# Optimization experiments

Hardware: AMD Instinct MI355X
Metric: run time of the kernel (lower is better)

## Reference

```python
"""One inference step of a one-layer hybrid decoder (parallel head groups: RG-LRU + multi-scale causal pooling, then a gated ConvFFN), run for a prompt group and a sample group that share the same weights.

Inputs:
  x_prompt        (BATCH, SEQ, D_MODEL)        new sequences, positions 0..SEQ-1
  x_sample        (DEC_BATCH, DEC_SEQ, D_MODEL) new tokens at positions PAST_LEN..PAST_LEN+DEC_SEQ-1
  state_lru_conv  (DEPTH, DEC_BATCH, LRU_CONV-1, D_LRU)   last 3 pre-conv rows of the RG-LRU branch
  state_lru_h     (DEPTH, DEC_BATCH, D_LRU)               RG-LRU hidden state
  state_pool      (DEPTH, DEC_BATCH, POOL_BUF, D_POOL)    last 15 pooling-input rows
  state_ffn_conv  (DEPTH, DEC_BATCH, FFN_CONV-1, 2*D_FF)  last 2 up-projected ConvFFN rows
  weights (leading DEPTH axis) and final_g (D_MODEL,)

Returns the tuple
  (y_prompt      (BATCH, SEQ, D_MODEL),
   y_sample      (DEC_BATCH, DEC_SEQ, D_MODEL),
   p_lru_conv    (DEPTH, BATCH, LRU_CONV-1, D_LRU),
   p_lru_h       (DEPTH, BATCH, D_LRU),
   p_pool        (DEPTH, BATCH, POOL_BUF, D_POOL),
   p_ffn_conv    (DEPTH, BATCH, FFN_CONV-1, 2*D_FF),
   s_lru_conv    (DEPTH, DEC_BATCH, LRU_CONV-1, D_LRU),
   s_lru_h       (DEPTH, DEC_BATCH, D_LRU),
   s_pool        (DEPTH, DEC_BATCH, POOL_BUF, D_POOL),
   s_ffn_conv    (DEPTH, DEC_BATCH, FFN_CONV-1, 2*D_FF))
"""
import jax, jax.numpy as jnp
from jax import lax

D_MODEL = 1024
BATCH = 8
SEQ = 2048
DEPTH = 1
DEC_BATCH = 128
DEC_SEQ = 8
PAST_LEN = 16384

D_MIX = D_MODEL
D_LRU = D_MIX // 2
D_POOL = D_MIX - D_LRU
N_LRU_HEADS = 8
LRU_HEAD_DIM = D_LRU // N_LRU_HEADS
LRU_CONV = 4
LRU_C = 8.0
POOL_WINDOWS = (2, 4, 8, 16)
N_POOL_GROUPS = len(POOL_WINDOWS)
POOL_GROUP_DIM = D_POOL // N_POOL_GROUPS
POOL_BUF = max(POOL_WINDOWS) - 1
D_IN = 2 * D_LRU + D_POOL
D_FF = 3 * D_MODEL
FFN_CONV = 3
EPS = 1e-6


def rmsnorm(x, g):
    xf = x.astype(jnp.float32)
    y = xf * lax.rsqrt(jnp.mean(xf * xf, axis=-1, keepdims=True) + EPS)
    return (y * g.astype(jnp.float32)).astype(x.dtype)


def causal_dwconv(x, buf, w, b):
    k = w.shape[0]
    s = x.shape[1]
    xp = jnp.concatenate([buf.astype(x.dtype), x], axis=1)
    y = xp[:, 0:s] * w[0]
    for j in range(1, k):
        y = y + xp[:, j:j + s] * w[j]
    y = y + b
    new_buf = xp[:, xp.shape[1] - (k - 1):]
    return y, new_buf.astype(buf.dtype)


def rg_lru(x, h0, wa, ba, wx, bx, lam):
    bsz, s, _ = x.shape
    xh = x.reshape(bsz, s, N_LRU_HEADS, LRU_HEAD_DIM)
    r = jax.nn.sigmoid(jnp.einsum('bshi,hij->bshj', xh, wa).reshape(bsz, s, D_LRU) + ba)
    i = jax.nn.sigmoid(jnp.einsum('bshi,hij->bshj', xh, wx).reshape(bsz, s, D_LRU) + bx)
    log_a = -LRU_C * r.astype(jnp.float32) * jax.nn.softplus(-lam.astype(jnp.float32))
    a = jnp.exp(log_a)
    mult = jnp.sqrt(-jnp.expm1(2.0 * log_a))
    bterm = mult * (i * x).astype(jnp.float32)
    bterm = bterm.at[:, 0].add(a[:, 0] * h0.astype(jnp.float32))

    def combine(left, right):
        al, bl = left
        ar, br = right
        return al * ar, ar * bl + br

    _, h = lax.associative_scan(combine, (a, bterm), axis=1)
    return h.astype(x.dtype), h[:, -1].astype(h0.dtype)


def pool_mixer(x, buf, wg, scale, start):
    bsz, s, _ = x.shape
    xp = jnp.concatenate([buf.astype(x.dtype), x], axis=1).astype(jnp.float32)
    cs = jnp.concatenate([jnp.zeros((bsz, 1, D_POOL), jnp.float32), jnp.cumsum(xp, axis=1)], axis=1)
    pos = start + jnp.arange(s)
    xt = xp[:, POOL_BUF:]
    outs = []
    for g, w in enumerate(POOL_WINDOWS):
        c0, c1 = g * POOL_GROUP_DIM, (g + 1) * POOL_GROUP_DIM
        hi = cs[:, POOL_BUF + 1:POOL_BUF + 1 + s, c0:c1]
        lo = cs[:, POOL_BUF + 1 - w:POOL_BUF + 1 - w + s, c0:c1]
        cnt = jnp.minimum(w, pos + 1).astype(jnp.float32)[None, :, None]
        outs.append((hi - lo) / cnt - xt[:, :, c0:c1])
    pooled = jnp.stack(outs, axis=2)
    y = jnp.einsum('bsgi,gij->bsgj', pooled, wg.astype(jnp.float32)).reshape(bsz, s, D_POOL)
    y = y * scale.astype(jnp.float32)
    new_buf = xp[:, xp.shape[1] - POOL_BUF:]
    return y.astype(x.dtype), new_buf.astype(buf.dtype)


def layer(x, lru_buf, h0, pool_buf, ffn_buf, start,
          norm1_g, w_in, lru_conv_w, lru_conv_b, lru_wa, lru_ba, lru_wx, lru_bx, lru_lambda,
          pool_w, pool_scale, w_out, norm2_g, ffn_up, ffn_conv_w, ffn_conv_b, ffn_down):
    h = rmsnorm(x, norm1_g)
    z = jnp.einsum('bsd,de->bse', h, w_in)
    zx = z[..., :D_LRU]
    zg = z[..., D_LRU:2 * D_LRU]
    zp = z[..., 2 * D_LRU:]
    xc, new_lru_buf = causal_dwconv(zx, lru_buf, lru_conv_w, lru_conv_b)
    hl, h_last = rg_lru(xc, h0, lru_wa, lru_ba, lru_wx, lru_bx, lru_lambda)
    lru_out = hl * jax.nn.gelu(zg)
    pool_out, new_pool_buf = pool_mixer(zp, pool_buf, pool_w, pool_scale, start)
    mixed = jnp.concatenate([lru_out, pool_out], axis=-1)
    x = x + jnp.einsum('bse,ed->bsd', mixed, w_out)
    h2 = rmsnorm(x, norm2_g)
    u = jnp.einsum('bsd,df->bsf', h2, ffn_up)
    uc, new_ffn_buf = causal_dwconv(u, ffn_buf, ffn_conv_w, ffn_conv_b)
    gate = uc[..., :D_FF]
    val = uc[..., D_FF:]
    x = x + jnp.einsum('bsf,fd->bsd', jax.nn.gelu(gate) * val, ffn_down)
    return x, new_lru_buf, h_last, new_pool_buf, new_ffn_buf


def setup_inputs(seed: int = 0) -> dict:
    key = jax.random.key(seed)
    ks = jax.random.split(key, 24)
    f32 = jnp.float32
    nrm = lambda k, shape, sc: jax.random.normal(k, shape, f32) * sc
    a0 = jax.random.uniform(ks[13], (DEPTH, D_LRU), f32, minval=0.9, maxval=0.999)
    return {
        "x_prompt": nrm(ks[0], (BATCH, SEQ, D_MODEL), 1.0),
        "x_sample": nrm(ks[1], (DEC_BATCH, DEC_SEQ, D_MODEL), 1.0),
        "state_lru_conv": nrm(ks[2], (DEPTH, DEC_BATCH, LRU_CONV - 1, D_LRU), 1.0),
        "state_lru_h": nrm(ks[3], (DEPTH, DEC_BATCH, D_LRU), 0.5),
        "state_pool": nrm(ks[4], (DEPTH, DEC_BATCH, POOL_BUF, D_POOL), 1.0),
        "state_ffn_conv": nrm(ks[5], (DEPTH, DEC_BATCH, FFN_CONV - 1, 2 * D_FF), 1.0),
        "norm1_g": 1.0 + nrm(ks[6], (DEPTH, D_MODEL), 0.05),
        "w_in": nrm(ks[7], (DEPTH, D_MODEL, D_IN), D_MODEL ** -0.5),
        "lru_conv_w": nrm(ks[8], (DEPTH, LRU_CONV, D_LRU), LRU_CONV ** -0.5),
        "lru_conv_b": nrm(ks[9], (DEPTH, D_LRU), 0.01),
        "lru_wa": nrm(ks[10], (DEPTH, N_LRU_HEADS, LRU_HEAD_DIM, LRU_HEAD_DIM), LRU_HEAD_DIM ** -0.5),
        "lru_ba": nrm(ks[11], (DEPTH, D_LRU), 0.01),
        "lru_wx": nrm(ks[12], (DEPTH, N_LRU_HEADS, LRU_HEAD_DIM, LRU_HEAD_DIM), LRU_HEAD_DIM ** -0.5),
        "lru_bx": nrm(ks[14], (DEPTH, D_LRU), 0.01),
        "lru_lambda": jnp.log(a0) - jnp.log1p(-a0),
        "pool_w": nrm(ks[15], (DEPTH, N_POOL_GROUPS, POOL_GROUP_DIM, POOL_GROUP_DIM), POOL_GROUP_DIM ** -0.5),
        "pool_scale": 0.5 + nrm(ks[16], (DEPTH, D_POOL), 0.05),
        "w_out": nrm(ks[17], (DEPTH, D_MIX, D_MODEL), D_MIX ** -0.5),
        "norm2_g": 1.0 + nrm(ks[18], (DEPTH, D_MODEL), 0.05),
        "ffn_up": nrm(ks[19], (DEPTH, D_MODEL, 2 * D_FF), D_MODEL ** -0.5),
        "ffn_conv_w": nrm(ks[20], (DEPTH, FFN_CONV, 2 * D_FF), FFN_CONV ** -0.5),
        "ffn_conv_b": nrm(ks[21], (DEPTH, 2 * D_FF), 0.01),
        "ffn_down": nrm(ks[22], (DEPTH, D_FF, D_MODEL), D_FF ** -0.5),
        "final_g": 1.0 + nrm(ks[23], (D_MODEL,), 0.05),
    }


def reference(x_prompt, x_sample, state_lru_conv, state_lru_h, state_pool, state_ffn_conv,
              norm1_g, w_in, lru_conv_w, lru_conv_b, lru_wa, lru_ba, lru_wx, lru_bx, lru_lambda,
              pool_w, pool_scale, w_out, norm2_g, ffn_up, ffn_conv_w, ffn_conv_b, ffn_down, final_g):
    dt = x_prompt.dtype
    xp, xs = x_prompt, x_sample
    p_lc, p_h, p_pb, p_fb = [], [], [], []
    s_lc, s_h, s_pb, s_fb = [], [], [], []
    for l in range(DEPTH):
        params = (norm1_g[l], w_in[l], lru_conv_w[l], lru_conv_b[l], lru_wa[l], lru_ba[l],
                  lru_wx[l], lru_bx[l], lru_lambda[l], pool_w[l], pool_scale[l], w_out[l],
                  norm2_g[l], ffn_up[l], ffn_conv_w[l], ffn_conv_b[l], ffn_down[l])
        xp, a1, a2, a3, a4 = layer(
            xp,
            jnp.zeros((BATCH, LRU_CONV - 1, D_LRU), dt),
            jnp.zeros((BATCH, D_LRU), dt),
            jnp.zeros((BATCH, POOL_BUF, D_POOL), dt),
            jnp.zeros((BATCH, FFN_CONV - 1, 2 * D_FF), dt),
            0, *params)
        p_lc.append(a1); p_h.append(a2); p_pb.append(a3); p_fb.append(a4)
        xs, b1, b2, b3, b4 = layer(
            xs, state_lru_conv[l], state_lru_h[l], state_pool[l], state_ffn_conv[l],
            PAST_LEN, *params)
        s_lc.append(b1); s_h.append(b2); s_pb.append(b3); s_fb.append(b4)
    y_prompt = rmsnorm(xp, final_g)
    y_sample = rmsnorm(xs, final_g)
    return (y_prompt, y_sample,
            jnp.stack(p_lc), jnp.stack(p_h), jnp.stack(p_pb), jnp.stack(p_fb),
            jnp.stack(s_lc), jnp.stack(s_h), jnp.stack(s_pb), jnp.stack(s_fb))
```

## Files before the change

### kernel.hip

```cpp
#include <hip/hip_runtime.h>
#include <hip/hip_cooperative_groups.h>
#include <cstdio>
#include <cstdint>
namespace cg = cooperative_groups;

#ifndef REP_MASK
#define REP_MASK 0
#endif
#ifndef MK_N_LAUNCHES
#define MK_N_LAUNCHES 1
#endif

#define LAS __attribute__((address_space(3)))
typedef unsigned short bf16_t;
typedef short bf16x8 __attribute__((ext_vector_type(8)));
typedef float f32x4 __attribute__((ext_vector_type(4)));
typedef float f32x2 __attribute__((ext_vector_type(2)));
typedef unsigned u32x4 __attribute__((ext_vector_type(4)));
typedef unsigned u32x2 __attribute__((ext_vector_type(2)));

constexpr int MP = 16384, MS = 1024, M = MP + MS, D = 1024, DIN = 1536, DL = 512, FF = 3072, FF2 = 6144;
constexpr int ZROWS = MP + 128 * 32;
constexpr int NBLK = 1024 + 128;
constexpr float EPS = 1e-6f;

constexpr size_t O_Y = 0, O_PLC = 17825792, O_PH = 17838080, O_PPOOL = 17842176, O_PFFN = 17903616,
                 O_SLC = 18001920, O_SH = 18198528, O_SPOOL = 18264064, O_SFFN = 19247104;

constexpr size_t MiB = 1u << 20;
constexpr size_t WS_WI = 1 * MiB, WS_WO = 4 * MiB, WS_WU = 6 * MiB, WS_WD = 18 * MiB;
constexpr size_t WS_WA = 24 * MiB, WS_WX = WS_WA + 65536, WS_PW = WS_WX + 65536;
constexpr size_t WS_RS1 = 25 * MiB, WS_RSS2 = WS_RS1 + 131072;
constexpr size_t WS_EDGE = 27 * MiB;
constexpr size_t WS_XB = 34 * MiB;
constexpr size_t WS_MIX = 68 * MiB;
constexpr size_t WS_Z = 102 * MiB;
constexpr size_t WS_HL = 162 * MiB, WS_PP = 202 * MiB;
constexpr size_t WS_ACT = 102 * MiB;
constexpr size_t WS_END = 242 * MiB;

constexpr int LDS_BYTES = 147456 + 256;
constexpr int LDS_MISC = 147456;
constexpr int LDS_X = 131072;

__device__ __forceinline__ unsigned cvt_pk_bf16(float lo, float hi) { unsigned r; asm volatile("v_cvt_pk_bf16_f32 %0, %1, %2" : "=v"(r) : "v"(lo), "v"(hi)); return r; }
__device__ __forceinline__ float bf_lo(unsigned u) { return __builtin_bit_cast(float, u << 16); }
__device__ __forceinline__ float bf_hi(unsigned u) { return __builtin_bit_cast(float, u & 0xffff0000u); }
__device__ __forceinline__ float bf_one(bf16_t u) { return __builtin_bit_cast(float, (unsigned)u << 16); }
__device__ __forceinline__ float wave_sum(float v) {
#pragma unroll
    for (int o = 1; o < 64; o <<= 1) v += __shfl_xor(v, o);
    return v;
}
#define DPP_SHR(n) (0x110 + (n))
#define DPP_ROR(n) (0x120 + (n))
template <int CTRL> __device__ __forceinline__ unsigned dppu(unsigned old, unsigned src) { return (unsigned)__builtin_amdgcn_update_dpp((int)old, (int)src, CTRL, 0xf, 0xf, false); }
template <int CTRL> __device__ __forceinline__ float dppf(float old, float src) {
    return __builtin_bit_cast(float, __builtin_amdgcn_update_dpp(__builtin_bit_cast(int, old), __builtin_bit_cast(int, src), CTRL, 0xf, 0xf, false));
}
template <int Dd> __device__ __forceinline__ unsigned shiftu(unsigned prev, unsigned cur) { return dppu<DPP_SHR(Dd)>(dppu<DPP_ROR(Dd)>(0u, prev), cur); }
template <int Dd> __device__ __forceinline__ float shiftf(float prev, float cur) { return dppf<DPP_SHR(Dd)>(dppf<DPP_ROR(Dd)>(0.f, prev), cur); }

__device__ __forceinline__ float sigmoidf_(float x) { return __builtin_amdgcn_rcpf(1.0f + __builtin_amdgcn_exp2f(-1.4426950409f * x)); }
__device__ __forceinline__ float gelu_tanh(float x) {
    const float k = -2.302208198f;
    const float p = x * (k + (k * 0.044715f) * (x * x));
    return x * __builtin_amdgcn_rcpf(1.0f + __builtin_amdgcn_exp2f(p));
}

namespace pg8 {
constexpr int BM = 256, BK = 64, HALF = 128, HTB = HALF * BK * 2, STAGE_BYTES = 8 * HTB, NXCD = 8, WGM = 8;
__host__ __device__ __forceinline__ int lds_byte(int r, int c) { const int st = (r >> 4) * 2 + (c >> 5), rr = r & 15, cc = c & 31, ob = rr * 64 + cc * 2; return st * 1024 + (ob ^ (((ob >> 9) & 1) << 5)); }
__host__ __device__ __forceinline__ void stage_rc(int b, int& R, int& C) { const int st = b / 1024, sb = b % 1024, swz = sb ^ (((sb >> 9) & 1) << 5); R = (st >> 1) * 16 + swz / 64; C = (st & 1) * 32 + (swz % 64) / 2; }
__host__ __device__ __forceinline__ int perm32(int rho) { const int n = rho >> 4, i = rho & 15; return 8 * (i >> 2) + 4 * n + (i & 3); }

struct Unit { int pm, pn; };
struct Gemm { const bf16_t* A; const bf16_t* Bt; int M, N, K; };

struct StaticOrder {
    int nM, nN, nwg, G, c;
    __host__ __device__ void init(int M_, int N_, int G_, int c_) { nM = M_ / BM; nN = N_ / BM; nwg = nM * nN; G = G_; c = c_; }
    __host__ __device__ bool next(int i, Unit& u) const {
        const long L = (long)i * G + c; if (L >= nwg) return false;
        int wgid = (int)L; { const int q = nwg / NXCD, r = nwg % NXCD, xcd = wgid % NXCD, off = wgid / NXCD; wgid = (xcd < r ? xcd * (q + 1) : r * (q + 1) + (xcd - r) * q) + off; }
        const int nig = WGM * nN, gid = wgid / nig, fm = gid * WGM, gsz = (nM - fm) < WGM ? (nM - fm) : WGM;
        u.pm = fm + ((wgid % nig) % gsz); u.pn = (wgid % nig) / gsz; return true;
    }
    __device__ __forceinline__ void a_ready(const Unit&) const {}
    __device__ __forceinline__ void done(const Unit&) const {}
};

template <class Epi, class Sched, bool ALIGN_EPI = false, bool SP2 = false>
__device__ __forceinline__ void gemm_phase(LAS unsigned char* lds, const Gemm g, const Sched& S, const Epi& E) {
    const int tid = threadIdx.x, wid = __builtin_amdgcn_readfirstlane(tid >> 6), lane = tid & 63, wr = wid >> 2, wc = wid & 3, fr = lane & 15, fq = lane >> 4;
    const int K = g.K, nt = K / BK;
    unsigned voffA[2], voffB[2];
#pragma unroll
    for (int i = 0; i < 2; ++i) { int R, C; stage_rc(tid * 16 + i * 8192, R, C); const int Rb = Epi::PERM ? ((R & ~31) + perm32(R & 31)) : R;
        voffA[i] = (unsigned)(R * K + C) * 2u; voffB[i] = (unsigned)(Rb * K + C) * 2u; }
    const size_t kstep = (size_t)(BK * 2);
    const size_t hstep = (size_t)HALF * K * 2;
    const size_t tstep = 2 * hstep;
    const unsigned ldsw = (unsigned)wid * 1024u;
    const int aoff = lds_byte(wr * 64 + fr, fq * 8), boff = lds_byte(wc * 32 + fr, fq * 8);
#define PG8_SA(b, h) (((b) * 2 + (h)) * HTB)
#define PG8_SB(b, h) ((4 + (b) * 2 + (h)) * HTB)
#define PG8_STAGE(bufoff, gbase, voff) do { _Pragma("unroll") for (int _i = 0; _i < 2; ++_i) \
        __builtin_amdgcn_global_load_lds((const unsigned*)((const char*)(gbase) + (voff)[_i]), (LAS unsigned*)(lds + (bufoff) + ldsw + _i * 8192), 16, 0, 0); } while (0)
#define PG8_LDA(dst, b, h) do { _Pragma("unroll") for (int m = 0; m < 4; ++m) _Pragma("unroll") for (int k = 0; k < 2; ++k) dst[m][k] = *(const LAS bf16x8*)(lds + PG8_SA(b, h) + aoff + m * 2048 + k * 1024); } while (0)
#define PG8_LDB(dst, b, h) do { _Pragma("unroll") for (int n = 0; n < 2; ++n) _Pragma("unroll") for (int k = 0; k < 2; ++k) dst[n][k] = *(const LAS bf16x8*)(lds + PG8_SB(b, h) + boff + n * 2048 + k * 1024); } while (0)
#define PG8_MMA(ai, bj, At, Bt) do { __builtin_amdgcn_s_setprio(1); _Pragma("unroll") for (int m = 0; m < 4; ++m) _Pragma("unroll") for (int n = 0; n < 2; ++n) _Pragma("unroll") for (int k = 0; k < 2; ++k) \
        acc[ai][bj][m][n] = __builtin_amdgcn_mfma_f32_16x16x32_bf16(Bt[n][k], At[m][k], acc[ai][bj][m][n], 0, 0, 0); __builtin_amdgcn_s_setprio(0); } while (0)
#define PG8_WAIT_V(n) asm volatile("s_waitcnt vmcnt(" #n ")" ::: "memory")
#define PG8_WAIT_L(n) asm volatile("s_waitcnt lgkmcnt(" #n ")" ::: "memory")
#define PG8_BAR __builtin_amdgcn_s_barrier()
#define PG8_SCHED __builtin_amdgcn_sched_barrier(0)
    Unit cur, nxt; int ui = 0;
    if (!S.next(0, cur)) return;
    f32x4 acc[2][2][4][2];
#pragma unroll
    for (int a = 0; a < 2; ++a)
#pragma unroll
        for (int b = 0; b < 2; ++b)
#pragma unroll
            for (int m = 0; m < 4; ++m)
#pragma unroll
                for (int n = 0; n < 2; ++n) acc[a][b][m][n] = (f32x4){0.f, 0.f, 0.f, 0.f};
    bf16x8 At[4][2], B0[2][2], B1[2][2];
    const char* cA = (const char*)g.A + (size_t)cur.pm * tstep; const char* cB = (const char*)g.Bt + (size_t)cur.pn * tstep;
    S.a_ready(cur);
    if constexpr (SP2) {
        PG8_STAGE(PG8_SB(0, 0), cB, voffB); PG8_STAGE(PG8_SB(0, 1), cB + hstep, voffB); PG8_STAGE(PG8_SA(0, 0), cA, voffA); PG8_STAGE(PG8_SA(0, 1), cA + hstep, voffA);
        if (wr == 1) PG8_BAR;
        PG8_WAIT_V(2); PG8_BAR;
        PG8_STAGE(PG8_SB(1, 0), cB + kstep, voffB); PG8_STAGE(PG8_SA(1, 0), cA + kstep, voffA); PG8_STAGE(PG8_SB(1, 1), cB + hstep + kstep, voffB);
        PG8_WAIT_V(6); PG8_BAR;
    } else {
        PG8_STAGE(PG8_SB(0, 0), cB, voffB); PG8_STAGE(PG8_SA(0, 0), cA, voffA); PG8_STAGE(PG8_SB(0, 1), cB + hstep, voffB); PG8_STAGE(PG8_SA(0, 1), cA + hstep, voffA);
        if (wr == 1) PG8_BAR;
        PG8_WAIT_V(4); PG8_BAR;
        PG8_STAGE(PG8_SB(1, 0), cB + kstep, voffB); PG8_STAGE(PG8_SA(1, 0), cA + kstep, voffA); PG8_STAGE(PG8_SB(1, 1), cB + hstep + kstep, voffB);
        PG8_WAIT_V(6); PG8_BAR;
    }
    for (;;) {
        const bool has_next = S.next(ui + 1, nxt);
        const char* nA = has_next ? (const char*)g.A + (size_t)nxt.pm * tstep : cA; const char* nB = has_next ? (const char*)g.Bt + (size_t)nxt.pn * tstep : cB;
        for (int t = 0; t < nt; t += 2) {
            const bool last = (t == nt - 2);
            const char* a1 = cA + (size_t)(t + 1) * kstep;
            const char* a2 = last ? nA : cA + (size_t)(t + 2) * kstep; const char* b2 = last ? nB : cB + (size_t)(t + 2) * kstep;
            const char* a3 = a2 + kstep; const char* b3 = b2 + kstep;
            if (last && has_next) S.a_ready(nxt);
            if constexpr (SP2) {
            PG8_LDB(B0, 0, 0); PG8_LDB(B1, 0, 1); PG8_SCHED; PG8_LDA(At, 0, 0); PG8_STAGE(PG8_SA(1, 1), a1 + hstep, voffA);
            PG8_WAIT_V(8); PG8_WAIT_L(0); PG8_BAR; PG8_MMA(0, 0, At, B0); PG8_MMA(0, 1, At, B1); PG8_BAR; PG8_SCHED;
            PG8_LDA(At, 0, 1); PG8_STAGE(PG8_SB(0, 0), b2, voffB); PG8_STAGE(PG8_SB(0, 1), b2 + hstep, voffB); PG8_STAGE(PG8_SA(0, 0), a2, voffA);
            PG8_WAIT_V(8); PG8_WAIT_L(0); PG8_BAR; PG8_MMA(1, 0, At, B0); PG8_MMA(1, 1, At, B1); PG8_BAR; PG8_SCHED;
            PG8_LDB(B0, 1, 0); PG8_LDB(B1, 1, 1); PG8_SCHED; PG8_LDA(At, 1, 0); PG8_STAGE(PG8_SA(0, 1), a2 + hstep, voffA);
            PG8_WAIT_V(8); PG8_WAIT_L(0); PG8_BAR; PG8_MMA(0, 0, At, B0); PG8_MMA(0, 1, At, B1); PG8_BAR; PG8_SCHED;
            PG8_LDA(At, 1, 1); PG8_STAGE(PG8_SB(1, 0), b3, voffB); PG8_STAGE(PG8_SB(1, 1), b3 + hstep, voffB); PG8_STAGE(PG8_SA(1, 0), a3, voffA);
            PG8_WAIT_V(8); PG8_WAIT_L(0); PG8_BAR; PG8_MMA(1, 0, At, B0); PG8_MMA(1, 1, At, B1); PG8_BAR; PG8_SCHED;
            } else {
            PG8_LDB(B0, 0, 0); PG8_SCHED; PG8_LDA(At, 0, 0); PG8_STAGE(PG8_SA(1, 1), a1 + hstep, voffA);
            PG8_WAIT_L(8); PG8_BAR; PG8_WAIT_L(0); PG8_MMA(0, 0, At, B0); PG8_BAR; PG8_SCHED;
            PG8_LDB(B1, 0, 1); PG8_STAGE(PG8_SB(0, 0), b2, voffB);
            PG8_BAR; PG8_WAIT_L(0); PG8_MMA(0, 1, At, B1); PG8_BAR;
            PG8_LDA(At, 0, 1); PG8_STAGE(PG8_SA(0, 0), a2, voffA);
            PG8_BAR; PG8_WAIT_L(0); PG8_MMA(1, 0, At, B0); PG8_BAR; PG8_SCHED;
            PG8_STAGE(PG8_SB(0, 1), b2 + hstep, voffB);
            PG8_WAIT_V(6); PG8_BAR; PG8_MMA(1, 1, At, B1); PG8_BAR;
            PG8_LDB(B0, 1, 0); PG8_SCHED; PG8_LDA(At, 1, 0); PG8_STAGE(PG8_SA(0, 1), a2 + hstep, voffA);
            PG8_WAIT_L(8); PG8_BAR; PG8_WAIT_L(0); PG8_MMA(0, 0, At, B0); PG8_BAR; PG8_SCHED;
            PG8_LDB(B1, 1, 1); PG8_STAGE(PG8_SB(1, 0), b3, voffB);
            PG8_BAR; PG8_WAIT_L(0); PG8_MMA(0, 1, At, B1); PG8_BAR;
            PG8_LDA(At, 1, 1); PG8_STAGE(PG8_SA(1, 0), a3, voffA);
            PG8_BAR; PG8_WAIT_L(0); PG8_MMA(1, 0, At, B0); PG8_BAR; PG8_SCHED;
            PG8_STAGE(PG8_SB(1, 1), b3 + hstep, voffB);
            PG8_WAIT_V(6); PG8_BAR; PG8_MMA(1, 1, At, B1); PG8_BAR;
            }
        }
        if constexpr (ALIGN_EPI) { if (wr == 0) PG8_BAR; }
        E(acc, cur, wr, wc, fr, fq); S.done(cur);
        if (!has_next) break;
#pragma unroll
        for (int a = 0; a < 2; ++a)
#pragma unroll
            for (int b = 0; b < 2; ++b)
#pragma unroll
                for (int m = 0; m < 4; ++m)
#pragma unroll
                    for (int n = 0; n < 2; ++n) acc[a][b][m][n] = (f32x4){0.f, 0.f, 0.f, 0.f};
        cur = nxt; cA = nA; cB = nB; ++ui;
        if constexpr (ALIGN_EPI) { if (wr == 1) PG8_BAR; }
    }
    PG8_WAIT_V(0);
    if constexpr (!ALIGN_EPI) { if (wr == 0) PG8_BAR; }
    PG8_BAR;
#undef PG8_SA
#undef PG8_SB
#undef PG8_STAGE
#undef PG8_LDA
#undef PG8_LDB
#undef PG8_MMA
#undef PG8_WAIT_V
#undef PG8_WAIT_L
#undef PG8_BAR
#undef PG8_SCHED
}
}
using pg8::Unit;

struct EpiZ {
    static constexpr bool PERM = true;
    bf16_t* Z; const float* rs1;
    __device__ __forceinline__ void operator()(const f32x4 (&acc)[2][2][4][2], const Unit& u, int wr, int wc, int fr, int fq) const {
        const int row0 = u.pm * 256 + wr * 64 + fr, col0 = u.pn * 256 + wc * 32 + 8 * fq;
#pragma unroll
        for (int ai = 0; ai < 2; ++ai)
#pragma unroll
            for (int m = 0; m < 4; ++m) {
                const int row = row0 + ai * 128 + m * 16; const float s = rs1[row];
                const int orow = row < MP ? row : MP + ((row - MP) >> 3) * 32 + 24 + (row & 7);
                bf16_t* rowp = Z + (size_t)orow * DIN + col0;
#pragma unroll
                for (int bj = 0; bj < 2; ++bj) { const f32x4 v0 = acc[ai][bj][m][0] * s, v1 = acc[ai][bj][m][1] * s;
                    u32x4 w; w.x = cvt_pk_bf16(v0[0], v0[1]); w.y = cvt_pk_bf16(v0[2], v0[3]); w.z = cvt_pk_bf16(v1[0], v1[1]); w.w = cvt_pk_bf16(v1[2], v1[3]);
                    *(u32x4*)(rowp + bj * 128) = w; }
            }
    }
};
struct EpiX1 {
    static constexpr bool PERM = true;
    const float* xp; const float* xs; float* y; bf16_t* X1B; float* rss2;
    __device__ __forceinline__ void operator()(const f32x4 (&acc)[2][2][4][2], const Unit& u, int wr, int wc, int fr, int fq) const {
        const int row0 = u.pm * 256 + wr * 64 + fr, col0 = u.pn * 256 + wc * 32 + 8 * fq;
#pragma unroll
        for (int ai = 0; ai < 2; ++ai)
#pragma unroll
            for (int m = 0; m < 4; ++m) {
                const int row = row0 + ai * 128 + m * 16;
                const float* xr = (row < MP ? xp + (size_t)row * D : xs + (size_t)(row - MP) * D) + col0;
                float* yr = y + (size_t)row * D + col0; bf16_t* br = X1B + (size_t)row * D + col0; float ss = 0.f;
#pragma unroll
                for (int bj = 0; bj < 2; ++bj) { const f32x4 v0 = acc[ai][bj][m][0] + *(const f32x4*)(xr + bj * 128), v1 = acc[ai][bj][m][1] + *(const f32x4*)(xr + bj * 128 + 4);
                    *(f32x4*)(yr + bj * 128) = v0; *(f32x4*)(yr + bj * 128 + 4) = v1;
                    u32x4 w; w.x = cvt_pk_bf16(v0[0], v0[1]); w.y = cvt_pk_bf16(v0[2], v0[3]); w.z = cvt_pk_bf16(v1[0], v1[1]); w.w = cvt_pk_bf16(v1[2], v1[3]);
                    *(u32x4*)(br + bj * 128) = w;
                    ss += (v0[0] * v0[0] + v0[1] * v0[1]) + (v0[2] * v0[2] + v0[3] * v0[3]) + (v1[0] * v1[0] + v1[1] * v1[1]) + (v1[2] * v1[2] + v1[3] * v1[3]); }
                ss += __shfl_xor(ss, 16); ss += __shfl_xor(ss, 32);
                if (fq == 0) rss2[(size_t)row * 16 + u.pn * 4 + wc] = ss;
            }
    }
};
struct EpiX2 {
    static constexpr bool PERM = true;
    float* y;
    __device__ __forceinline__ void operator()(const f32x4 (&acc)[2][2][4][2], const Unit& u, int wr, int wc, int fr, int fq) const {
        const int row0 = u.pm * 256 + wr * 64 + fr, col0 = u.pn * 256 + wc * 32 + 8 * fq;
#pragma unroll
        for (int ai = 0; ai < 2; ++ai)
#pragma unroll
            for (int m = 0; m < 4; ++m) {
                float* yr = y + (size_t)(row0 + ai * 128 + m * 16) * D + col0;
#pragma unroll
                for (int bj = 0; bj < 2; ++bj) { const f32x4 v0 = acc[ai][bj][m][0] + *(const f32x4*)(yr + bj * 128), v1 = acc[ai][bj][m][1] + *(const f32x4*)(yr + bj * 128 + 4);
                    *(f32x4*)(yr + bj * 128) = v0; *(f32x4*)(yr + bj * 128 + 4) = v1; }
            }
    }
};
struct EpiFfn {
    static constexpr bool PERM = true;
    bf16_t* ACT; const float* rss2; const float* cw; const float* cb; const float* stf; float* edge; float* outp; float* outs; LAS unsigned char* lx;
    template <bool SAMPLE>
    __device__ __forceinline__ void body(f32x4 (&acc)[2][2][4][2], const Unit& u, int, int, int, int) const {
        LAS float* RS = (LAS float*)lx; LAS float* XCH = RS + 256;
        int tid = threadIdx.x; asm volatile("" : "+v"(tid));
        const int wid = __builtin_amdgcn_readfirstlane(tid >> 6), wr = wid >> 2, wc = wid & 3, fr = tid & 15, fq = (tid >> 4) & 3;
        { const int row = tid >> 1, half = tid & 1; const f32x4* p = (const f32x4*)(rss2 + (size_t)(u.pm * 256 + row) * 16 + half * 8);
          const f32x4 a = p[0], b = p[1]; float s = ((a[0] + a[1]) + (a[2] + a[3])) + ((b[0] + b[1]) + (b[2] + b[3]));
          s += __shfl_xor(s, 1);
          if (!half) RS[row] = rsqrtf(s * (1.0f / D) + EPS); }
        asm volatile("s_waitcnt lgkmcnt(0)" ::: "memory"); __builtin_amdgcn_s_barrier(); asm volatile("" ::: "memory");
        const int cw0 = wc * 32 + 8 * fq;
        const LAS float* rsw = RS + wr * 64 + fr;
        if (!SAMPLE) {
            if (fr >= 14) {
#pragma unroll
                for (int ai = 0; ai < 2; ++ai) { const int seg = 2 * ai + wr; const float s = rsw[ai * 128 + 48];
                    if (seg < 3) {
#pragma unroll
                        for (int bj = 0; bj < 2; ++bj)
#pragma unroll
                            for (int n = 0; n < 2; ++n) *(LAS f32x4*)(XCH + (seg * 2 + (fr - 14)) * 256 + bj * 128 + cw0 + 4 * n) = acc[ai][bj][3][n] * s; } }
            }
            if (wr == 0 && fr < 2) { float* e = edge + ((size_t)u.pm * 4 + fr) * FF2 + u.pn * 128 + cw0; const float s = rsw[0];
#pragma unroll
                for (int bj = 0; bj < 2; ++bj)
#pragma unroll
                    for (int n = 0; n < 2; ++n) *(f32x4*)(e + bj * FF + 4 * n) = acc[0][bj][0][n] * s; }
            if (wr == 1 && fr >= 14) { float* e = edge + ((size_t)u.pm * 4 + 2 + (fr - 14)) * FF2 + u.pn * 128 + cw0; const float s = rsw[128 + 48];
#pragma unroll
                for (int bj = 0; bj < 2; ++bj)
#pragma unroll
                    for (int n = 0; n < 2; ++n) *(f32x4*)(e + bj * FF + 4 * n) = acc[1][bj][3][n] * s;
                if ((u.pm & 7) == 7) { float* o = outp + ((size_t)(u.pm >> 3) * 2 + (fr - 14)) * FF2 + u.pn * 128 + cw0;
#pragma unroll
                    for (int bj = 0; bj < 2; ++bj)
#pragma unroll
                        for (int n = 0; n < 2; ++n) *(f32x4*)(o + bj * FF + 4 * n) = acc[1][bj][3][n] * s; } }
        } else {
            if ((fr & 7) >= 6) {
#pragma unroll
                for (int ai = 0; ai < 2; ++ai)
#pragma unroll
                    for (int m = 0; m < 4; ++m) { const int b = ((u.pm - 64) * 256 + ai * 128 + wr * 64 + m * 16 + fr) >> 3; const float s = rsw[ai * 128 + m * 16];
                        float* o = outs + ((size_t)b * 2 + ((fr & 7) - 6)) * FF2 + u.pn * 128 + cw0;
#pragma unroll
                        for (int bj = 0; bj < 2; ++bj)
#pragma unroll
                            for (int n = 0; n < 2; ++n) *(f32x4*)(o + bj * FF + 4 * n) = acc[ai][bj][m][n] * s; }
            }
        }
        asm volatile("s_waitcnt lgkmcnt(0)" ::: "memory"); __builtin_amdgcn_s_barrier(); asm volatile("" ::: "memory");
        unsigned keep[2][2][2][4];
#pragma unroll
        for (int n = 0; n < 2; ++n)
#pragma unroll
        for (int jp = 0; jp < 2; ++jp) {
            __builtin_amdgcn_sched_barrier(0);
            const int c0 = cw0 + 4 * n + 2 * jp, gcol = u.pn * 128 + c0, vcol = FF + gcol;
            const f32x2 wg0 = *(const f32x2*)(cw + gcol), wg1 = *(const f32x2*)(cw + FF2 + gcol), wg2 = *(const f32x2*)(cw + 2 * FF2 + gcol), bg = *(const f32x2*)(cb + gcol);
            const f32x2 wv0 = *(const f32x2*)(cw + vcol), wv1 = *(const f32x2*)(cw + FF2 + vcol), wv2 = *(const f32x2*)(cw + 2 * FF2 + vcol), bv = *(const f32x2*)(cb + vcol);
            f32x2 p1g, p2g, p1v, p2v;
#pragma unroll
            for (int ai = 0; ai < 2; ++ai) {
                if (!SAMPLE) {
                    const int seg = 2 * ai + wr;
                    if (seg == 0) { p1g = p2g = p1v = p2v = (f32x2){0.f, 0.f}; }
                    else { const LAS float* xb = XCH + (seg - 1) * 512 + c0;
                        p1g = *(const LAS f32x2*)(xb + 256); p2g = *(const LAS f32x2*)(xb + (fr & 1) * 256);
                        p1v = *(const LAS f32x2*)(xb + 256 + 128); p2v = *(const LAS f32x2*)(xb + (fr & 1) * 256 + 128); }
                }
#pragma unroll
                for (int m = 0; m < 4; ++m) {
                    const float s = rsw[ai * 128 + m * 16];
                    const f32x2 g = (f32x2){acc[ai][0][m][n][2 * jp], acc[ai][0][m][n][2 * jp + 1]} * s, v = (f32x2){acc[ai][1][m][n][2 * jp], acc[ai][1][m][n][2 * jp + 1]} * s;
                    f32x2 g1, g2, v1, v2;
                    if (!SAMPLE) {
#pragma unroll
                        for (int j = 0; j < 2; ++j) { g1[j] = dppf<DPP_SHR(1)>(p1g[j], g[j]); g2[j] = dppf<DPP_SHR(2)>(p2g[j], g[j]);
                            v1[j] = dppf<DPP_SHR(1)>(p1v[j], v[j]); v2[j] = dppf<DPP_SHR(2)>(p2v[j], v[j]); }
#pragma unroll
                        for (int j = 0; j < 2; ++j) { p1g[j] = dppf<DPP_ROR(1)>(0.f, g[j]); p2g[j] = dppf<DPP_ROR(2)>(0.f, g[j]);
                            p1v[j] = dppf<DPP_ROR(1)>(0.f, v[j]); p2v[j] = dppf<DPP_ROR(2)>(0.f, v[j]); }
                    } else {
                        const int b = ((u.pm - 64) * 256 + ai * 128 + wr * 64 + m * 16 + fr) >> 3, sq = fr & 7;
#pragma unroll
                        for (int j = 0; j < 2; ++j) { g1[j] = dppf<DPP_SHR(1)>(0.f, g[j]); g2[j] = dppf<DPP_SHR(2)>(0.f, g[j]);
                            v1[j] = dppf<DPP_SHR(1)>(0.f, v[j]); v2[j] = dppf<DPP_SHR(2)>(0.f, v[j]); }
                        if (sq < 2) { const float* sp = stf + ((size_t)b * 2 + sq) * FF2; g2 = *(const f32x2*)(sp + gcol); v2 = *(const f32x2*)(sp + vcol);
                            if (sq == 0) { g1 = *(const f32x2*)(sp + FF2 + gcol); v1 = *(const f32x2*)(sp + FF2 + vcol); } }
                    }
                    const f32x2 ug = bg + wg0 * g2 + wg1 * g1 + wg2 * g, uv = bv + wv0 * v2 + wv1 * v1 + wv2 * v;
                    keep[n][jp][ai][m] = cvt_pk_bf16(gelu_tanh(ug[0]) * uv[0], gelu_tanh(ug[1]) * uv[1]);
                }
            }
        }
        __builtin_amdgcn_sched_barrier(0);
#pragma unroll
        for (int ai = 0; ai < 2; ++ai)
#pragma unroll
            for (int m = 0; m < 4; ++m)
                *(u32x4*)(ACT + (size_t)(u.pm * 256 + ai * 128 + wr * 64 + m * 16 + fr) * FF + u.pn * 128 + cw0) = (u32x4){keep[0][0][ai][m], keep[0][1][ai][m], keep[1][0][ai][m], keep[1][1][ai][m]};
    }
    __device__ __forceinline__ void operator()(f32x4 (&acc)[2][2][4][2], const Unit& u, int wr, int wc, int fr, int fq) const {
        if (u.pm >= 64) body<true>(acc, u, wr, wc, fr, fq); else body<false>(acc, u, wr, wc, fr, fq);
    }
};

struct Args { const float* in[24]; float* out; unsigned char* ws; int ph_lo, ph_hi; };
enum { I_XP = 0, I_XS, I_SLC, I_SH, I_SPOOL, I_SFFN, I_G1, I_WIN, I_LCW, I_LCB, I_WA, I_BA, I_WX, I_BX, I_LAM, I_PW, I_PSC, I_WOUT, I_G2, I_UP, I_FCW, I_FCB, I_DOWN, I_GF };

__device__ __forceinline__ void p0_transpose_item(const float* W, int K, int N, bf16_t* WT, const float* kscale, bool up_map, LAS float* scr, int item, int lane) {
    const int nblk = N / 32, kb = item / nblk, nb = item % nblk, k0 = 64 * kb, n0 = 32 * nb;
    int drow0 = n0;
    if (up_map) { const int bj = n0 / FF, f = n0 % FF; drow0 = 256 * (f >> 7) + 128 * bj + (f & 127); }
#pragma unroll 8
    for (int i = 0; i < 32; ++i) { const int kk = 2 * i + (lane >> 5); float v = W[(size_t)(k0 + kk) * N + n0 + (lane & 31)]; if (kscale) v *= kscale[k0 + kk]; scr[kk * 33 + (lane & 31)] = v; }
    asm volatile("s_waitcnt lgkmcnt(0)" ::: "memory");
    const int c = lane & 7;
#pragma unroll
    for (int j = 0; j < 4; ++j) { const int n = (lane >> 3) + 8 * j; const LAS float* s = scr + (8 * c) * 33 + n;
        u32x4 o; o.x = cvt_pk_bf16(s[0 * 33], s[1 * 33]); o.y = cvt_pk_bf16(s[2 * 33], s[3 * 33]); o.z = cvt_pk_bf16(s[4 * 33], s[5 * 33]); o.w = cvt_pk_bf16(s[6 * 33], s[7 * 33]);
        *(u32x4*)(WT + (size_t)(drow0 + n) * K + k0 + 8 * c) = o; }
    asm volatile("s_waitcnt lgkmcnt(0)" ::: "memory");
}

struct MixCtx { const bf16_t* Z; float* HL; float* PP; bf16_t* MIX; const float* pscale; };

__device__ __forceinline__ void blk_desc(int blk, int& zrow0, bool& hasprev, int& segmask) {
    if (blk < 1024) { zrow0 = blk * 16; hasprev = (blk & 127) != 0; segmask = 15; }
    else { zrow0 = MP + (blk - 1024) * 32 + 16; hasprev = true; segmask = 7; }
}

__device__ __forceinline__ void lru_item(const MixCtx& C, int h, int blk, const bf16x8 (&WA)[4][2], const bf16x8 (&WX)[4][2], const LAS float* KC, int lane) {
    const int r = lane & 15, q = lane >> 4;
    int zrow0, segmask; bool hasprev; blk_desc(blk, zrow0, hasprev, segmask);
    const bf16_t* zp = C.Z + (size_t)(zrow0 + r) * DIN + h * 64 + q * 8;
    u32x4 zc[2], zq[2];
    zc[0] = *(const u32x4*)zp; zc[1] = *(const u32x4*)(zp + 32);
    zq[0] = zq[1] = (u32x4){0u, 0u, 0u, 0u};
    if (hasprev) { zq[0] = *(const u32x4*)(zp - 16 * DIN); zq[1] = *(const u32x4*)(zp - 16 * DIN + 32); }
    float xc[2][8]; bf16x8 Bf[2];
#pragma unroll
    for (int kb = 0; kb < 2; ++kb) {
        const LAS float* kc = KC + kb * 32 + q * 8;
        f32x4 w[4][2], bb[2];
#pragma unroll
        for (int t = 0; t < 4; ++t) { w[t][0] = *(const LAS f32x4*)(kc + t * 64); w[t][1] = *(const LAS f32x4*)(kc + t * 64 + 4); }
        bb[0] = *(const LAS f32x4*)(kc + 256); bb[1] = *(const LAS f32x4*)(kc + 260);
#pragma unroll
        for (int i2 = 0; i2 < 4; ++i2) {
            const unsigned c0 = zc[kb][i2], pv = zq[kb][i2];
            const unsigned s1 = shiftu<1>(pv, c0), s2 = shiftu<2>(pv, c0), s3 = shiftu<3>(pv, c0);
            const int e = 2 * i2, hh = e >> 2, ee = e & 3;
            xc[kb][e]     = bb[hh][ee]     + w[3][hh][ee]     * bf_lo(c0) + w[2][hh][ee]     * bf_lo(s1) + w[1][hh][ee]     * bf_lo(s2) + w[0][hh][ee]     * bf_lo(s3);
            xc[kb][e + 1] = bb[hh][ee + 1] + w[3][hh][ee + 1] * bf_hi(c0) + w[2][hh][ee + 1] * bf_hi(s1) + w[1][hh][ee + 1] * bf_hi(s2) + w[0][hh][ee + 1] * bf_hi(s3);
        }
        u32x4 pk; pk.x = cvt_pk_bf16(xc[kb][0], xc[kb][1]); pk.y = cvt_pk_bf16(xc[kb][2], xc[kb][3]); pk.z = cvt_pk_bf16(xc[kb][4], xc[kb][5]); pk.w = cvt_pk_bf16(xc[kb][6], xc[kb][7]);
        Bf[kb] = __builtin_bit_cast(bf16x8, pk);
    }
    const bool m1 = (r & segmask) < 1, m2 = (r & segmask) < 2, m4 = (r & segmask) < 4, m8 = (r & segmask) < 8;
#pragma unroll
    for (int n = 0; n < 4; ++n) {
        const int kb = n >> 1, half = n & 1;
        f32x4 R = {0.f, 0.f, 0.f, 0.f}, I = {0.f, 0.f, 0.f, 0.f};
        R = __builtin_amdgcn_mfma_f32_16x16x32_bf16(WA[n][0], Bf[0], R, 0, 0, 0); R = __builtin_amdgcn_mfma_f32_16x16x32_bf16(WA[n][1], Bf[1], R, 0, 0, 0);
        I = __builtin_amdgcn_mfma_f32_16x16x32_bf16(WX[n][0], Bf[0], I, 0, 0, 0); I = __builtin_amdgcn_mfma_f32_16x16x32_bf16(WX[n][1], Bf[1], I, 0, 0, 0);
        const LAS float* kc = KC + kb * 32 + q * 8 + half * 4;
        const f32x4 ba = *(const LAS f32x4*)(kc + 320), bx = *(const LAS f32x4*)(kc + 384), sp = *(const LAS f32x4*)(kc + 448);
        f32x4 a, b;
#pragma unroll
        for (int j = 0; j < 4; ++j) {
            const float rg = sigmoidf_(R[j] + ba[j]), ig = sigmoidf_(I[j] + bx[j]);
            const float la = -8.0f * rg * sp[j];
            a[j] = __builtin_amdgcn_exp2f(1.4426950409f * la);
            const float x2 = 2.0f * la;
            const float mm = x2 > -0.125f ? -x2 * (1.0f + x2 * (0.5f + x2 * (0.16666667f + x2 * (0.041666667f + x2 * 0.0083333333f)))) : 1.0f - a[j] * a[j];
            b[j] = sqrtf(mm) * ig * xc[kb][half * 4 + j];
        }
#define SCAN_STEP(Dd, MSK) _Pragma("unroll") for (int j = 0; j < 4; ++j) { float ap = dppf<DPP_SHR(Dd)>(1.0f, a[j]), bp = dppf<DPP_SHR(Dd)>(0.0f, b[j]); \
            if (MSK) { ap = 1.0f; bp = 0.0f; } b[j] = a[j] * bp + b[j]; a[j] = a[j] * ap; }
        SCAN_STEP(1, m1) SCAN_STEP(2, m2) SCAN_STEP(4, m4) SCAN_STEP(8, m8)
#undef SCAN_STEP
        const size_t o = (size_t)(zrow0 + r) * DL + h * 64 + kb * 32 + q * 8 + half * 4;
        *(f32x4*)(C.PP + o) = a; *(f32x4*)(C.HL + o) = b;
    }
}

__device__ __forceinline__ void pool_item(const MixCtx& C, int g, int blk, const LAS unsigned char* PWL, int lane) {
    const int r = lane & 15, q = lane >> 4;
    int zrow0, segmask; bool hasprev; blk_desc(blk, zrow0, hasprev, segmask);
    const bool prompt = blk < 1024;
    const int orow = prompt ? zrow0 + r : MP + (blk - 1024) * 8 + (r - 8);
    const bool valid = prompt || r >= 8;
    const int w = 2 << g;
    int cnt = w; if (prompt) { const int t1 = ((zrow0 + r) & 2047) + 1; cnt = t1 < w ? t1 : w; }
    const float inv = 1.0f / (float)cnt;
    const bf16_t* zp = C.Z + (size_t)(zrow0 + r) * DIN + 1024 + g * 128 + q * 8;
    bf16x8 Bf[4];
#pragma unroll
    for (int ks = 0; ks < 4; ++ks) {
        const u32x4 c = *(const u32x4*)(zp + ks * 32);
        u32x4 p = {0u, 0u, 0u, 0u}; if (hasprev) p = *(const u32x4*)(zp + ks * 32 - 16 * DIN);
        float pl[8];
#pragma unroll
        for (int e = 0; e < 8; ++e) {
            const float x = (e & 1) ? bf_hi(c[e >> 1]) : bf_lo(c[e >> 1]);
            float PS = (e & 1) ? bf_hi(p[e >> 1]) : bf_lo(p[e >> 1]);
            float S = x;
            S += shiftf<1>(PS, S);
            if (g >= 1) { PS += dppf<DPP_SHR(1)>(0.f, PS); S += shiftf<2>(PS, S); }
            if (g >= 2) { PS += dppf<DPP_SHR(2)>(0.f, PS); S += shiftf<4>(PS, S); }
            if (g >= 3) { PS += dppf<DPP_SHR(4)>(0.f, PS); S += shiftf<8>(PS, S); }
            pl[e] = S * inv - x;
        }
        u32x4 pk; pk.x = cvt_pk_bf16(pl[0], pl[1]); pk.y = cvt_pk_bf16(pl[2], pl[3]); pk.z = cvt_pk_bf16(pl[4], pl[5]); pk.w = cvt_pk_bf16(pl[6], pl[7]);
        Bf[ks] = __builtin_bit_cast(bf16x8, pk);
    }
#pragma unroll
    for (int m2 = 0; m2 < 4; ++m2) {
        f32x4 y[2];
#pragma unroll
        for (int half = 0; half < 2; ++half) {
            const int out = m2 * 32 + (r >> 2) * 8 + half * 4 + (r & 3);
            const LAS unsigned char* wrow = PWL + (g * 128 + out) * 256;
            f32x4 Dv = {0.f, 0.f, 0.f, 0.f};
#pragma unroll
            for (int ks = 0; ks < 4; ++ks) { const bf16x8 A = *(const LAS bf16x8*)(wrow + (((ks * 4 + q) ^ r) << 4)); Dv = __builtin_amdgcn_mfma_f32_16x16x32_bf16(A, Bf[ks], Dv, 0, 0, 0); }
            const f32x4 sc = *(const f32x4*)(C.pscale + g * 128 + m2 * 32 + q * 8 + half * 4);
            y[half] = Dv * sc;
        }
        if (valid) { u32x4 pk; pk.x = cvt_pk_bf16(y[0][0], y[0][1]); pk.y = cvt_pk_bf16(y[0][2], y[0][3]); pk.z = cvt_pk_bf16(y[1][0], y[1][1]); pk.w = cvt_pk_bf16(y[1][2], y[1][3]);
            *(u32x4*)(C.MIX + (size_t)orow * D + 512 + g * 128 + m2 * 32 + q * 8) = pk; }
    }
}

#define XB_TMO      128
#define XB_XCNT(j)  (256  + 64 * (j))
#define XB_XSUB(j)  (1280 + 64 * (j))
#define XB_XGEN(j)  (2304 + 64 * (j))
#define XB_TOP      3328
#define XB_TOPGEN   3392
#define XCD_BAR_WORDS 3456
#define XB_SPIN_CAP (1u << 22)
__device__ __forceinline__ unsigned xb_ld(unsigned* p)              { return __hip_atomic_load(p, __ATOMIC_RELAXED, __HIP_MEMORY_SCOPE_AGENT); }
__device__ __forceinline__ unsigned xb_add(unsigned* p, unsigned v) { return __hip_atomic_fetch_add(p, v, __ATOMIC_RELAXED, __HIP_MEMORY_SCOPE_AGENT); }
__device__ __forceinline__ unsigned xb_xcc_id() { return (unsigned)__builtin_amdgcn_s_getreg((3 << 11) | 20) & 0xFu; }
#define XB_SPIN(cond, bar) do { unsigned _sp = 0; while (cond) { __builtin_amdgcn_s_sleep(1); \
    if ((++_sp & 255u) == 0u) { if (xb_ld(&(bar)[XB_TMO])) break; if (_sp > XB_SPIN_CAP) { atomicAdd(&(bar)[XB_TMO], 1u); break; } } } } while (0)
struct XcdBarrier { unsigned* bar; unsigned x; volatile LAS unsigned* st; };
__device__ __forceinline__ XcdBarrier xcd_barrier_post(unsigned* bar, volatile LAS unsigned* st) {
    XcdBarrier b; b.bar = bar; b.x = xb_xcc_id(); b.st = st;
    if (threadIdx.x == 0) (void)xb_add(&bar[XB_XCNT(b.x)], 1u);
    return b;
}
__device__ __forceinline__ void xcd_barrier_complete(unsigned* bar, unsigned x, unsigned& nloc, unsigned& nx) {
    const unsigned G = gridDim.x * gridDim.y * gridDim.z;
    unsigned sum, cnt, mine, sp = 0u;
    for (;;) {
        sum = 0u; cnt = 0u; mine = 0u;
#pragma unroll
        for (unsigned j = 0; j < 16; ++j) { const unsigned c = xb_ld(&bar[XB_XCNT(j)]); sum += c; cnt += (c > 0u) ? 1u : 0u; mine = (j == x) ? c : mine; }
        if (sum == G) break;
        __builtin_amdgcn_s_sleep(1);
        if ((++sp & 255u) == 0u) { if (xb_ld(&bar[XB_TMO])) break; if (sp > XB_SPIN_CAP) { atomicAdd(&bar[XB_TMO], 1u); break; } }
    }
    nloc = mine > 0u ? mine : 1u; nx = cnt > 0u ? cnt : 1u;
}
__device__ __forceinline__ void xcd_barrier(const XcdBarrier& b) {
    asm volatile("s_waitcnt vmcnt(0)" ::: "memory");
    __syncthreads();
    if (threadIdx.x == 0) {
        unsigned* bar = b.bar;
        __builtin_amdgcn_s_waitcnt(0);
        unsigned nloc = b.st[0], nx = b.st[1];
        if (nloc == 0u) { xcd_barrier_complete(bar, b.x, nloc, nx); b.st[0] = nloc; b.st[1] = nx; }
        const unsigned old = xb_add(&bar[XB_XSUB(b.x)], 1u);
        const unsigned gen = old / nloc;
        if (old + 1u == (gen + 1u) * nloc) {
            __builtin_amdgcn_fence(__ATOMIC_RELEASE, "agent");
            asm volatile("s_waitcnt vmcnt(0)" ::: "memory");
            const unsigned og = xb_add(&bar[XB_TOP], 1u);
            const unsigned tg = og / nx;
            if (og + 1u == (tg + 1u) * nx) xb_add(&bar[XB_TOPGEN], 1u);
            else XB_SPIN(xb_ld(&bar[XB_TOPGEN]) == tg, bar);
            __builtin_amdgcn_fence(__ATOMIC_ACQUIRE, "agent");
            xb_add(&bar[XB_XGEN(b.x)], 1u);
            asm volatile("s_waitcnt vmcnt(0)" ::: "memory");
        } else {
            XB_SPIN(xb_ld(&bar[XB_XGEN(b.x)]) == gen, bar);
            __builtin_amdgcn_fence(__ATOMIC_ACQUIRE, "agent");
            asm volatile("s_waitcnt vmcnt(0)" ::: "memory");
        }
    }
    __syncthreads();
}

__global__ void __launch_bounds__(512, 2) fwd_kernel(Args args) {
    extern __shared__ __attribute__((aligned(16))) unsigned char lds_raw[];
    LAS unsigned char* lds = (LAS unsigned char*)lds_raw;
    cg::grid_group grid = cg::this_grid();
    const int G = gridDim.x, NGW = G * 8, NGT = G * 512;
#define TID_SETUP int tid = threadIdx.x; asm volatile("" : "+v"(tid)); const int lane = tid & 63, wave = __builtin_amdgcn_readfirstlane(tid >> 6), gw = blockIdx.x * 8 + wave, gt = blockIdx.x * 512 + tid; (void)lane; (void)gw; (void)gt;
    unsigned char* ws = args.ws; float* out = args.out;
    bf16_t* Wi_t = (bf16_t*)(ws + WS_WI); bf16_t* Wo_t = (bf16_t*)(ws + WS_WO); bf16_t* Wu_t = (bf16_t*)(ws + WS_WU); bf16_t* Wd_t = (bf16_t*)(ws + WS_WD);
    bf16_t* WA_t = (bf16_t*)(ws + WS_WA); bf16_t* WX_t = (bf16_t*)(ws + WS_WX); bf16_t* PW_t = (bf16_t*)(ws + WS_PW);
    float* rs1 = (float*)(ws + WS_RS1); float* rss2 = (float*)(ws + WS_RSS2); float* edge = (float*)(ws + WS_EDGE);
    bf16_t* XB = (bf16_t*)(ws + WS_XB); bf16_t* MIX = (bf16_t*)(ws + WS_MIX); bf16_t* Z = (bf16_t*)(ws + WS_Z);
    float* HL = (float*)(ws + WS_HL); float* PP = (float*)(ws + WS_PP); bf16_t* ACT = (bf16_t*)(ws + WS_ACT);
    const int lo = args.ph_lo, hi = args.ph_hi;
#define IN(k) (lo <= (k) && (k) < hi)
#define REPS(k) ((((REP_MASK) >> (k)) & 1) + 1)
#define SEAM(k) do { if (IN(k) && IN((k) + 1)) xcd_barrier(bar); } while (0)
    for (int u_ = threadIdx.x; u_ < 64; u_ += 512) ((LAS unsigned*)(lds + LDS_MISC))[u_] = 0u;
    __syncthreads();
    XcdBarrier bar; bar.bar = (unsigned*)ws; bar.x = 0; bar.st = (volatile LAS unsigned*)(lds + LDS_MISC);
    if (hi - lo > 1) bar = xcd_barrier_post((unsigned*)ws, (volatile LAS unsigned*)(lds + LDS_MISC));
    if (hi > 1000) grid.sync();

    if (IN(0)) for (int rep_ = 0; rep_ < REPS(0); ++rep_) {
        if (rep_) xcd_barrier(bar);
        TID_SETUP
        LAS float* scr = (LAS float*)(lds + wave * 16384);
        constexpr int I_WI = 16 * 48, I_WO = 16 * 32, I_WU = 16 * 192, I_WD = 48 * 32, I_G = 8 * 2, I_P = 4 * 8;
        constexpr int NIT = I_WI + I_WO + I_WU + I_WD + 2 * I_G + I_P;
        for (int it = gw; it < NIT; it += NGW) {
            int r = it;
            if (r < I_WU) { p0_transpose_item(args.in[I_UP], D, FF2, Wu_t, args.in[I_G2], true, scr, r, lane); continue; } r -= I_WU;
            if (r < I_WD) { p0_transpose_item(args.in[I_DOWN], FF, D, Wd_t, nullptr, false, scr, r, lane); continue; } r -= I_WD;
            if (r < I_WI) { p0_transpose_item(args.in[I_WIN], D, DIN, Wi_t, args.in[I_G1], false, scr, r, lane); continue; } r -= I_WI;
            if (r < I_WO) { p0_transpose_item(args.in[I_WOUT], D, D, Wo_t, nullptr, false, scr, r, lane); continue; } r -= I_WO;
            if (r < I_G) { p0_transpose_item(args.in[I_WA] + (r >> 1) * 4096, 64, 64, WA_t + (r >> 1) * 4096, nullptr, false, scr, r & 1, lane); continue; } r -= I_G;
            if (r < I_G) { p0_transpose_item(args.in[I_WX] + (r >> 1) * 4096, 64, 64, WX_t + (r >> 1) * 4096, nullptr, false, scr, r & 1, lane); continue; } r -= I_G;
            p0_transpose_item(args.in[I_PW] + (r >> 3) * 16384, 128, 128, PW_t + (r >> 3) * 16384, nullptr, false, scr, r & 7, lane);
        }
        for (int m = gw; m < M; m += NGW) {
            const float* xrow = m < MP ? args.in[I_XP] + (size_t)m * D : args.in[I_XS] + (size_t)(m - MP) * D;
            const f32x4* xr = (const f32x4*)xrow + lane; f32x4 v[4]; float s = 0.f;
#pragma unroll
            for (int j = 0; j < 4; ++j) { v[j] = xr[64 * j]; s += (v[j][0] * v[j][0] + v[j][1] * v[j][1]) + (v[j][2] * v[j][2] + v[j][3] * v[j][3]); }
            s = wave_sum(s);
            if (lane == 0) rs1[m] = rsqrtf(s * (1.0f / D) + EPS);
            u32x2* o8 = (u32x2*)(XB + (size_t)m * D) + lane;
#pragma unroll
            for (int j = 0; j < 4; ++j) { u32x2 w; w.x = cvt_pk_bf16(v[j][0], v[j][1]); w.y = cvt_pk_bf16(v[j][2], v[j][3]); o8[64 * j] = w; }
        }
        for (int it = gw; it < 128 * 24; it += NGW) {
            const int b = it / 24, r = it % 24;
            bf16_t* zr = Z + (size_t)(MP + b * 32 + r) * DIN;
#pragma unroll
            for (int j = 0; j < 3; ++j) {
                const int c = lane * 8 + 512 * j; u32x4 w = {0u, 0u, 0u, 0u};
                const float* src = nullptr;
                if (j == 0 && r >= 21) src = args.in[I_SLC] + ((size_t)b * 3 + (r - 21)) * 512 + c;
                if (j == 2 && r >= 9) src = args.in[I_SPOOL] + ((size_t)b * 15 + (r - 9)) * 512 + (c - 1024);
                if (src) { const f32x4 a = *(const f32x4*)src, bq = *(const f32x4*)(src + 4); w.x = cvt_pk_bf16(a[0], a[1]); w.y = cvt_pk_bf16(a[2], a[3]); w.z = cvt_pk_bf16(bq[0], bq[1]); w.w = cvt_pk_bf16(bq[2], bq[3]); }
                *(u32x4*)(zr + c) = w;
            }
        }
        for (int i = gt; i < 128 * 7 * 512; i += NGT) { const int b = i / 3584, rem = i % 3584; out[O_SPOOL + (size_t)b * 7680 + rem] = args.in[I_SPOOL][(size_t)b * 7680 + 4096 + rem]; }
    }
    SEAM(0);

    if (IN(1)) for (int rep_ = 0; rep_ < REPS(1); ++rep_) {
        if (rep_) xcd_barrier(bar);
        pg8::Gemm g{XB, Wi_t, M, DIN, D}; pg8::StaticOrder S; S.init(M, DIN, G, (int)blockIdx.x);
        EpiZ E{Z, rs1};
        pg8::gemm_phase<EpiZ, pg8::StaticOrder, true, true>(lds, g, S, E);
    }
    SEAM(1);

    if (IN(2)) for (int rep_ = 0; rep_ < REPS(2); ++rep_) {
        if (rep_) xcd_barrier(bar);
        TID_SETUP
        for (int ch = tid; ch < 8192; ch += 512) { const int row = ch >> 4, c = ch & 15, o = row & 127, key = ((o >> 3) & 3) * 4 + (o & 3);
            *(LAS u32x4*)(lds + row * 256 + ((c ^ key) << 4)) = *(const u32x4*)(PW_t + (size_t)row * 128 + c * 8); }
        __syncthreads();
        MixCtx C{Z, HL, PP, MIX, args.in[I_PSC]};
        LAS float* KC = (LAS float*)(lds + LDS_X + wave * 2048);
        {
            const int i0 = (int)((long)gw * (8 * NBLK) / NGW), i1 = (int)((long)(gw + 1) * (8 * NBLK) / NGW);
            int curh = -1; bf16x8 WA[4][2], WX[4][2];
#pragma unroll
            for (int n = 0; n < 4; ++n)
#pragma unroll
                for (int k = 0; k < 2; ++k) { WA[n][k] = (bf16x8){0, 0, 0, 0, 0, 0, 0, 0}; WX[n][k] = WA[n][k]; }
            for (int it = i0; it < i1; ++it) {
                const int h = it / NBLK, blk = it % NBLK;
                if (h != curh) {
                    curh = h;
                    asm volatile("s_waitcnt lgkmcnt(0)" ::: "memory");
                    const int ch = h * 64 + lane;
#pragma unroll
                    for (int t = 0; t < 4; ++t) KC[t * 64 + lane] = args.in[I_LCW][t * 512 + ch];
                    KC[256 + lane] = args.in[I_LCB][ch]; KC[320 + lane] = args.in[I_BA][ch]; KC[384 + lane] = args.in[I_BX][ch];
                    { const float lam = args.in[I_LAM][ch]; KC[448 + lane] = log1pf(expf(-lam)); }
                    const int rho = lane & 15, qq = lane >> 4;
#pragma unroll
                    for (int n = 0; n < 4; ++n) { const int o = (n >> 1) * 32 + (rho >> 2) * 8 + (n & 1) * 4 + (rho & 3);
#pragma unroll
                        for (int k = 0; k < 2; ++k) { WA[n][k] = *(const bf16x8*)(WA_t + (size_t)(h * 64 + o) * 64 + k * 32 + qq * 8); WX[n][k] = *(const bf16x8*)(WX_t + (size_t)(h * 64 + o) * 64 + k * 32 + qq * 8); } }
                    asm volatile("s_waitcnt lgkmcnt(0)" ::: "memory");
                }
                lru_item(C, h, blk, WA, WX, KC, lane);
                asm volatile("" ::: "memory");
            }
        }
        {
            const int gwr = NGW - 1 - gw;
            const int i0 = (int)((long)gwr * (4 * NBLK) / NGW), i1 = (int)((long)(gwr + 1) * (4 * NBLK) / NGW);
            for (int it = i0; it < i1; ++it) { pool_item(C, it / NBLK, it % NBLK, lds, lane); asm volatile("" ::: "memory"); }
        }
        __syncthreads();
    }
    SEAM(2);

    if (IN(3)) for (int rep_ = 0; rep_ < REPS(3); ++rep_) {
        if (rep_) xcd_barrier(bar);
        TID_SETUP
        for (int id = gw; id < 2048 + 1024; id += NGW) {
            if (id < 2048) {
                const int b = id >> 8, ck = (id & 255) >> 3, c = (id & 7) * 64 + lane; const size_t base = (size_t)b * 2048;
                float carry = 0.f;
                for (int k = 0; k < 4 * ck; ++k) { const size_t o = (base + 16 * k + 15) * DL + c; carry = PP[o] * carry + HL[o]; }
                float h = 0.f;
#pragma unroll 4
                for (int t = 0; t < 64; ++t) { const size_t row = base + 64 * ck + t; const size_t o = row * DL + c;
                    h = HL[o] + PP[o] * carry; if ((t & 15) == 15) carry = h;
                    const float zg = bf_one(Z[row * DIN + 512 + c]);
                    MIX[row * D + c] = (bf16_t)(cvt_pk_bf16(h * gelu_tanh(zg), 0.f) & 0xffffu); }
                if (ck == 31) out[O_PH + b * 512 + c] = h;
            } else {
                const int sid = id - 2048, b = sid >> 3, c = (sid & 7) * 64 + lane;
                const float carry = args.in[I_SH][b * 512 + c]; float h = 0.f;
#pragma unroll
                for (int s = 0; s < 8; ++s) { const size_t zr = (size_t)MP + b * 32 + 24 + s; const size_t o = zr * DL + c;
                    h = HL[o] + PP[o] * carry;
                    const float zg = bf_one(Z[zr * DIN + 512 + c]);
                    MIX[((size_t)MP + b * 8 + s) * D + c] = (bf16_t)(cvt_pk_bf16(h * gelu_tanh(zg), 0.f) & 0xffffu); }
                out[O_SH + b * 512 + c] = h;
            }
        }
        for (int i = gt; i < 8 * 3 * 512; i += NGT) { const int b = i / 1536, k = (i % 1536) >> 9, c = i & 511; out[O_PLC + i] = bf_one(Z[((size_t)b * 2048 + 2045 + k) * DIN + c]); }
        for (int i = gt; i < 8 * 15 * 512; i += NGT) { const int b = i / 7680, k = (i % 7680) >> 9, c = i & 511; out[O_PPOOL + i] = bf_one(Z[((size_t)b * 2048 + 2033 + k) * DIN + 1024 + c]); }
        for (int i = gt; i < 128 * 3 * 512; i += NGT) { const int b = i / 1536, k = (i % 1536) >> 9, c = i & 511; out[O_SLC + i] = bf_one(Z[((size_t)MP + b * 32 + 29 + k) * DIN + c]); }
        for (int i = gt; i < 128 * 8 * 512; i += NGT) { const int b = i >> 12, s = (i >> 9) & 7, c = i & 511; out[O_SPOOL + (size_t)b * 7680 + (7 + s) * 512 + c] = bf_one(Z[((size_t)MP + b * 32 + 24 + s) * DIN + 1024 + c]); }
    }
    SEAM(3);

    if (IN(4)) for (int rep_ = 0; rep_ < REPS(4); ++rep_) {
        if (rep_) xcd_barrier(bar);
        pg8::Gemm g{MIX, Wo_t, M, D, D}; pg8::StaticOrder S; S.init(M, D, G, (int)blockIdx.x);
        EpiX1 E{args.in[I_XP], args.in[I_XS], out + O_Y, XB, rss2};
        pg8::gemm_phase<EpiX1, pg8::StaticOrder, true, true>(lds, g, S, E);
    }
    SEAM(4);

    if (IN(5)) for (int rep_ = 0; rep_ < REPS(5); ++rep_) {
        if (rep_) xcd_barrier(bar);
        pg8::Gemm g{XB, Wu_t, M, FF2, D}; pg8::StaticOrder S; S.init(M, FF2, G, (int)blockIdx.x);
        EpiFfn E{ACT, rss2, args.in[I_FCW], args.in[I_FCB], args.in[I_SFFN], edge, out + O_PFFN, out + O_SFFN, lds + LDS_X};
        pg8::gemm_phase<EpiFfn, pg8::StaticOrder, true, true>(lds, g, S, E);
    }
    SEAM(5);

    if (IN(6)) for (int rep_ = 0; rep_ < REPS(6); ++rep_) {
        if (rep_) xcd_barrier(bar);
        TID_SETUP
        const float* cw = args.in[I_FCW]; const float* cb = args.in[I_FCB];
        for (int i = gt; i < 64 * FF; i += NGT) {
            const int pm = i / FF, f = i % FF;
            if ((pm & 7) == 0) continue;
            const float* L = edge + ((size_t)(pm - 1) * 4 + 2) * FF2; const float* F = edge + (size_t)pm * 4 * FF2;
            float a0, a1;
            { const float l0 = L[f], l1 = L[FF2 + f], f0 = F[f], f1 = F[FF2 + f]; const float w0 = cw[f], w1 = cw[FF2 + f], w2 = cw[2 * FF2 + f], bb = cb[f];
              a0 = bb + w0 * l0 + w1 * l1 + w2 * f0; a1 = bb + w0 * l1 + w1 * f0 + w2 * f1; }
            float v0, v1;
            { const int fv = FF + f; const float l0 = L[fv], l1 = L[FF2 + fv], f0 = F[fv], f1 = F[FF2 + fv]; const float w0 = cw[fv], w1 = cw[FF2 + fv], w2 = cw[2 * FF2 + fv], bb = cb[fv];
              v0 = bb + w0 * l0 + w1 * l1 + w2 * f0; v1 = bb + w0 * l1 + w1 * f0 + w2 * f1; }
            ACT[(size_t)(pm * 256) * FF + f] = (bf16_t)(cvt_pk_bf16(gelu_tanh(a0) * v0, 0.f) & 0xffffu);
            ACT[(size_t)(pm * 256 + 1) * FF + f] = (bf16_t)(cvt_pk_bf16(gelu_tanh(a1) * v1, 0.f) & 0xffffu);
        }
    }
    SEAM(6);

    if (IN(7)) for (int rep_ = 0; rep_ < REPS(7); ++rep_) {
        if (rep_) xcd_barrier(bar);
        pg8::Gemm g{ACT, Wd_t, M, D, FF}; pg8::StaticOrder S; S.init(M, D, G, (int)blockIdx.x);
        EpiX2 E{out + O_Y};
        pg8::gemm_phase<EpiX2, pg8::StaticOrder, true, true>(lds, g, S, E);
    }
    SEAM(7);

    if (IN(8)) for (int rep_ = 0; rep_ < REPS(8); ++rep_) {
        if (rep_) xcd_barrier(bar);
        TID_SETUP
        f32x4 gf[4];
#pragma unroll
        for (int j = 0; j < 4; ++j) gf[j] = ((const f32x4*)args.in[I_GF])[lane + 64 * j];
        for (int m = gw; m < M; m += NGW) {
            f32x4* yr = (f32x4*)(out + O_Y + (size_t)m * D) + lane; f32x4 v[4]; float s = 0.f;
#pragma unroll
            for (int j = 0; j < 4; ++j) { v[j] = yr[64 * j]; s += (v[j][0] * v[j][0] + v[j][1] * v[j][1]) + (v[j][2] * v[j][2] + v[j][3] * v[j][3]); }
            s = wave_sum(s); const float rstd = rsqrtf(s * (1.0f / D) + EPS);
#pragma unroll
            for (int j = 0; j < 4; ++j) yr[64 * j] = v[j] * rstd * gf[j];
        }
    }
#undef IN
#undef SEAM
}

extern "C" void kernel_launch(void* const* d_in, const int* in_sizes, int n_in, void* d_out, int out_size, void* d_ws, size_t ws_size, hipStream_t stream) {
    static int grid = 0;
    if (grid == 0) {
        if (n_in != 24 || ws_size < WS_END) { fprintf(stderr, "kernel_launch: unexpected n_in %d / ws %zu\n", n_in, ws_size); grid = -1; return; }
        int dev = 0, cus = 0, per_cu = 0;
        if (hipGetDevice(&dev) != hipSuccess || hipDeviceGetAttribute(&cus, hipDeviceAttributeMultiprocessorCount, dev) != hipSuccess) { grid = -1; return; }
        if (hipFuncSetAttribute((const void*)fwd_kernel, hipFuncAttributeMaxDynamicSharedMemorySize, LDS_BYTES) != hipSuccess) { fprintf(stderr, "kernel_launch: hipFuncSetAttribute failed\n"); grid = -1; return; }
        if (hipOccupancyMaxActiveBlocksPerMultiprocessor(&per_cu, (const void*)fwd_kernel, 512, LDS_BYTES) != hipSuccess || per_cu < 1) { fprintf(stderr, "kernel_launch: occupancy query says %d\n", per_cu); (void)hipGetLastError(); per_cu = 1; }
        grid = cus * 1;
    }
    if (grid < 0) return;
    Args a{};
    for (int i = 0; i < 24; ++i) a.in[i] = (const float*)d_in[i];
    a.out = (float*)d_out; a.ws = (unsigned char*)d_ws;
#if MK_N_LAUNCHES == 1
    a.ph_lo = 0; a.ph_hi = 9;
    if (hipMemsetAsync(d_ws, 0, 65536, stream) != hipSuccess) { fprintf(stderr, "kernel_launch: memset failed\n"); return; }
    void* kargs[] = {&a};
    hipError_t e = hipLaunchCooperativeKernel((const void*)fwd_kernel, dim3(grid), dim3(512), kargs, LDS_BYTES, stream);
    if (e != hipSuccess) fprintf(stderr, "cooperative launch failed: %s (grid %d)\n", hipGetErrorString(e), grid);
#else
    for (int p = 0; p < 9; ++p) { a.ph_lo = p; a.ph_hi = p + 1; hipLaunchKernelGGL(fwd_kernel, dim3(grid), dim3(512), LDS_BYTES, stream, a); }
#endif
}
```

Measured before the change: 842.1 us.

## Split-K sample down-proj, defer weight transposes into GEMM tails, batch scan loads

Runs the sample rows of the down projection as a split-K GEMM (8 K-slices) that writes fp32 partials, which the final RMSNorm phase sums. The Wout, up and down weight transposes move out of phase 0 into the idle blocks at the tail of earlier GEMM phases. The RMSNorm prologue now handles two rows per wave, the weight transpose loads all values before scaling, and the LRU carry scan batches 16 loads at a time. Together these aim to fill tail-wave imbalance and hide memory latency, at the cost of extra partial-buffer traffic and more register pressure.

```diff
diff --git a/kernel.hip b/kernel.hip
--- a/kernel.hip
+++ b/kernel.hip
@@ -37,6 +37,7 @@
 constexpr size_t WS_Z = 102 * MiB;
 constexpr size_t WS_HL = 162 * MiB, WS_PP = 202 * MiB;
 constexpr size_t WS_ACT = 102 * MiB;
+constexpr size_t WS_PART = 34 * MiB;
 constexpr size_t WS_END = 242 * MiB;
 
 constexpr int LDS_BYTES = 147456 + 256;
@@ -74,8 +75,8 @@
 __host__ __device__ __forceinline__ void stage_rc(int b, int& R, int& C) { const int st = b / 1024, sb = b % 1024, swz = sb ^ (((sb >> 9) & 1) << 5); R = (st >> 1) * 16 + swz / 64; C = (st & 1) * 32 + (swz % 64) / 2; }
 __host__ __device__ __forceinline__ int perm32(int rho) { const int n = rho >> 4, i = rho & 15; return 8 * (i >> 2) + 4 * n + (i & 3); }
 
-struct Unit { int pm, pn; };
-struct Gemm { const bf16_t* A; const bf16_t* Bt; int M, N, K; };
+struct Unit { int pm, pn, k0; };
+struct Gemm { const bf16_t* A; const bf16_t* Bt; int M, N, K, ld; };
 
 struct StaticOrder {
     int nM, nN, nwg, G, c;
@@ -84,16 +85,26 @@
         const long L = (long)i * G + c; if (L >= nwg) return false;
         int wgid = (int)L; { const int q = nwg / NXCD, r = nwg % NXCD, xcd = wgid % NXCD, off = wgid / NXCD; wgid = (xcd < r ? xcd * (q + 1) : r * (q + 1) + (xcd - r) * q) + off; }
         const int nig = WGM * nN, gid = wgid / nig, fm = gid * WGM, gsz = (nM - fm) < WGM ? (nM - fm) : WGM;
-        u.pm = fm + ((wgid % nig) % gsz); u.pn = (wgid % nig) / gsz; return true;
+        u.pm = fm + ((wgid % nig) % gsz); u.pn = (wgid % nig) / gsz; u.k0 = 0; return true;
     }
     __device__ __forceinline__ void a_ready(const Unit&) const {}
     __device__ __forceinline__ void done(const Unit&) const {}
 };
 
+struct SplitOrder {
+    int G, c, nsplit, klen;
+    __host__ __device__ bool next(int i, Unit& u) const {
+        const int L = i * G + c; if (L >= 16 * nsplit) return false;
+        const int tile = L / nsplit, ks = L % nsplit; u.pm = 64 + (tile >> 2); u.pn = tile & 3; u.k0 = ks * klen; return true;
+    }
+    __device__ __forceinline__ void a_ready(const Unit&) const {}
+    __device__ __forceinline__ void done(const Unit&) const {}
+};
+
 template <class Epi, class Sched, bool ALIGN_EPI = false, bool SP2 = false>
 __device__ __forceinline__ void gemm_phase(LAS unsigned char* lds, const Gemm g, const Sched& S, const Epi& E) {
     const int tid = threadIdx.x, wid = __builtin_amdgcn_readfirstlane(tid >> 6), lane = tid & 63, wr = wid >> 2, wc = wid & 3, fr = lane & 15, fq = lane >> 4;
-    const int K = g.K, nt = K / BK;
+    const int K = g.ld, nt = g.K / BK;
     unsigned voffA[2], voffB[2];
 #pragma unroll
     for (int i = 0; i < 2; ++i) { int R, C; stage_rc(tid * 16 + i * 8192, R, C); const int Rb = Epi::PERM ? ((R & ~31) + perm32(R & 31)) : R;
@@ -127,7 +138,7 @@
 #pragma unroll
                 for (int n = 0; n < 2; ++n) acc[a][b][m][n] = (f32x4){0.f, 0.f, 0.f, 0.f};
     bf16x8 At[4][2], B0[2][2], B1[2][2];
-    const char* cA = (const char*)g.A + (size_t)cur.pm * tstep; const char* cB = (const char*)g.Bt + (size_t)cur.pn * tstep;
+    const char* cA = (const char*)g.A + (size_t)cur.pm * tstep + (size_t)cur.k0 * 2; const char* cB = (const char*)g.Bt + (size_t)cur.pn * tstep + (size_t)cur.k0 * 2;
     S.a_ready(cur);
     if constexpr (SP2) {
         PG8_STAGE(PG8_SB(0, 0), cB, voffB); PG8_STAGE(PG8_SB(0, 1), cB + hstep, voffB); PG8_STAGE(PG8_SA(0, 0), cA, voffA); PG8_STAGE(PG8_SA(0, 1), cA + hstep, voffA);
@@ -144,7 +155,7 @@
     }
     for (;;) {
         const bool has_next = S.next(ui + 1, nxt);
-        const char* nA = has_next ? (const char*)g.A + (size_t)nxt.pm * tstep : cA; const char* nB = has_next ? (const char*)g.Bt + (size_t)nxt.pn * tstep : cB;
+        const char* nA = has_next ? (const char*)g.A + (size_t)nxt.pm * tstep + (size_t)nxt.k0 * 2 : cA; const char* nB = has_next ? (const char*)g.Bt + (size_t)nxt.pn * tstep + (size_t)nxt.k0 * 2 : cB;
         for (int t = 0; t < nt; t += 2) {
             const bool last = (t == nt - 2);
             const char* a1 = cA + (size_t)(t + 1) * kstep;
@@ -210,10 +221,12 @@
 }
 using pg8::Unit;
 
+#define EPI_IDS int tid_ = threadIdx.x; asm volatile("" : "+v"(tid_)); const int wid_ = __builtin_amdgcn_readfirstlane(tid_ >> 6), wr = wid_ >> 2, wc = wid_ & 3, fr = tid_ & 15, fq = (tid_ >> 4) & 3;
 struct EpiZ {
     static constexpr bool PERM = true;
     bf16_t* Z; const float* rs1;
-    __device__ __forceinline__ void operator()(const f32x4 (&acc)[2][2][4][2], const Unit& u, int wr, int wc, int fr, int fq) const {
+    __device__ __forceinline__ void operator()(const f32x4 (&acc)[2][2][4][2], const Unit& u, int, int, int, int) const {
+        EPI_IDS
         const int row0 = u.pm * 256 + wr * 64 + fr, col0 = u.pn * 256 + wc * 32 + 8 * fq;
 #pragma unroll
         for (int ai = 0; ai < 2; ++ai)
@@ -232,7 +245,8 @@
 struct EpiX1 {
     static constexpr bool PERM = true;
     const float* xp; const float* xs; float* y; bf16_t* X1B; float* rss2;
-    __device__ __forceinline__ void operator()(const f32x4 (&acc)[2][2][4][2], const Unit& u, int wr, int wc, int fr, int fq) const {
+    __device__ __forceinline__ void operator()(const f32x4 (&acc)[2][2][4][2], const Unit& u, int, int, int, int) const {
+        EPI_IDS
         const int row0 = u.pm * 256 + wr * 64 + fr, col0 = u.pn * 256 + wc * 32 + 8 * fq;
 #pragma unroll
         for (int ai = 0; ai < 2; ++ai)
@@ -255,7 +269,8 @@
 struct EpiX2 {
     static constexpr bool PERM = true;
     float* y;
-    __device__ __forceinline__ void operator()(const f32x4 (&acc)[2][2][4][2], const Unit& u, int wr, int wc, int fr, int fq) const {
+    __device__ __forceinline__ void operator()(const f32x4 (&acc)[2][2][4][2], const Unit& u, int, int, int, int) const {
+        EPI_IDS
         const int row0 = u.pm * 256 + wr * 64 + fr, col0 = u.pn * 256 + wc * 32 + 8 * fq;
 #pragma unroll
         for (int ai = 0; ai < 2; ++ai)
@@ -265,6 +280,24 @@
 #pragma unroll
                 for (int bj = 0; bj < 2; ++bj) { const f32x4 v0 = acc[ai][bj][m][0] + *(const f32x4*)(yr + bj * 128), v1 = acc[ai][bj][m][1] + *(const f32x4*)(yr + bj * 128 + 4);
                     *(f32x4*)(yr + bj * 128) = v0; *(f32x4*)(yr + bj * 128 + 4) = v1; }
+            }
+    }
+};
+constexpr int KSPLIT = 8;
+struct EpiPart {
+    static constexpr bool PERM = true;
+    float* part;
+    __device__ __forceinline__ void operator()(const f32x4 (&acc)[2][2][4][2], const Unit& u, int, int, int, int) const {
+        EPI_IDS
+        const int row0 = (u.pm - 64) * 256 + wr * 64 + fr, col0 = u.pn * 256 + wc * 32 + 8 * fq;
+        float* pb = part + (size_t)(u.k0 / (FF / KSPLIT)) * MS * D;
+#pragma unroll
+        for (int ai = 0; ai < 2; ++ai)
+#pragma unroll
+            for (int m = 0; m < 4; ++m) {
+                float* yr = pb + (size_t)(row0 + ai * 128 + m * 16) * D + col0;
+#pragma unroll
+                for (int bj = 0; bj < 2; ++bj) { *(f32x4*)(yr + bj * 128) = acc[ai][bj][m][0]; *(f32x4*)(yr + bj * 128 + 4) = acc[ai][bj][m][1]; }
             }
     }
 };
@@ -385,8 +418,15 @@
     const int nblk = N / 32, kb = item / nblk, nb = item % nblk, k0 = 64 * kb, n0 = 32 * nb;
     int drow0 = n0;
     if (up_map) { const int bj = n0 / FF, f = n0 % FF; drow0 = 256 * (f >> 7) + 128 * bj + (f & 127); }
-#pragma unroll 8
-    for (int i = 0; i < 32; ++i) { const int kk = 2 * i + (lane >> 5); float v = W[(size_t)(k0 + kk) * N + n0 + (lane & 31)]; if (kscale) v *= kscale[k0 + kk]; scr[kk * 33 + (lane & 31)] = v; }
+    float tv[32];
+#pragma unroll
+    for (int i = 0; i < 32; ++i) { const int kk = 2 * i + (lane >> 5); tv[i] = W[(size_t)(k0 + kk) * N + n0 + (lane & 31)]; }
+    if (kscale) {
+#pragma unroll
+        for (int i = 0; i < 32; ++i) tv[i] *= kscale[k0 + 2 * i + (lane >> 5)];
+    }
+#pragma unroll
+    for (int i = 0; i < 32; ++i) scr[(2 * i + (lane >> 5)) * 33 + (lane & 31)] = tv[i];
     asm volatile("s_waitcnt lgkmcnt(0)" ::: "memory");
     const int c = lane & 7;
 #pragma unroll
@@ -578,7 +618,7 @@
     bf16_t* WA_t = (bf16_t*)(ws + WS_WA); bf16_t* WX_t = (bf16_t*)(ws + WS_WX); bf16_t* PW_t = (bf16_t*)(ws + WS_PW);
     float* rs1 = (float*)(ws + WS_RS1); float* rss2 = (float*)(ws + WS_RSS2); float* edge = (float*)(ws + WS_EDGE);
     bf16_t* XB = (bf16_t*)(ws + WS_XB); bf16_t* MIX = (bf16_t*)(ws + WS_MIX); bf16_t* Z = (bf16_t*)(ws + WS_Z);
-    float* HL = (float*)(ws + WS_HL); float* PP = (float*)(ws + WS_PP); bf16_t* ACT = (bf16_t*)(ws + WS_ACT);
+    float* HL = (float*)(ws + WS_HL); float* PP = (float*)(ws + WS_PP); bf16_t* ACT = (bf16_t*)(ws + WS_ACT); float* part = (float*)(ws + WS_PART);
     const int lo = args.ph_lo, hi = args.ph_hi;
 #define IN(k) (lo <= (k) && (k) < hi)
 #define REPS(k) ((((REP_MASK) >> (k)) & 1) + 1)
@@ -593,28 +633,34 @@
         if (rep_) xcd_barrier(bar);
         TID_SETUP
         LAS float* scr = (LAS float*)(lds + wave * 16384);
-        constexpr int I_WI = 16 * 48, I_WO = 16 * 32, I_WU = 16 * 192, I_WD = 48 * 32, I_G = 8 * 2, I_P = 4 * 8;
-        constexpr int NIT = I_WI + I_WO + I_WU + I_WD + 2 * I_G + I_P;
+        constexpr int I_WI = 16 * 48, I_G = 8 * 2, I_P = 4 * 8;
+        constexpr int NIT = I_WI + 2 * I_G + I_P;
         for (int it = gw; it < NIT; it += NGW) {
             int r = it;
-            if (r < I_WU) { p0_transpose_item(args.in[I_UP], D, FF2, Wu_t, args.in[I_G2], true, scr, r, lane); continue; } r -= I_WU;
-            if (r < I_WD) { p0_transpose_item(args.in[I_DOWN], FF, D, Wd_t, nullptr, false, scr, r, lane); continue; } r -= I_WD;
             if (r < I_WI) { p0_transpose_item(args.in[I_WIN], D, DIN, Wi_t, args.in[I_G1], false, scr, r, lane); continue; } r -= I_WI;
-            if (r < I_WO) { p0_transpose_item(args.in[I_WOUT], D, D, Wo_t, nullptr, false, scr, r, lane); continue; } r -= I_WO;
             if (r < I_G) { p0_transpose_item(args.in[I_WA] + (r >> 1) * 4096, 64, 64, WA_t + (r >> 1) * 4096, nullptr, false, scr, r & 1, lane); continue; } r -= I_G;
             if (r < I_G) { p0_transpose_item(args.in[I_WX] + (r >> 1) * 4096, 64, 64, WX_t + (r >> 1) * 4096, nullptr, false, scr, r & 1, lane); continue; } r -= I_G;
             p0_transpose_item(args.in[I_PW] + (r >> 3) * 16384, 128, 128, PW_t + (r >> 3) * 16384, nullptr, false, scr, r & 7, lane);
         }
-        for (int m = gw; m < M; m += NGW) {
-            const float* xrow = m < MP ? args.in[I_XP] + (size_t)m * D : args.in[I_XS] + (size_t)(m - MP) * D;
-            const f32x4* xr = (const f32x4*)xrow + lane; f32x4 v[4]; float s = 0.f;
-#pragma unroll
-            for (int j = 0; j < 4; ++j) { v[j] = xr[64 * j]; s += (v[j][0] * v[j][0] + v[j][1] * v[j][1]) + (v[j][2] * v[j][2] + v[j][3] * v[j][3]); }
-            s = wave_sum(s);
-            if (lane == 0) rs1[m] = rsqrtf(s * (1.0f / D) + EPS);
-            u32x2* o8 = (u32x2*)(XB + (size_t)m * D) + lane;
-#pragma unroll
-            for (int j = 0; j < 4; ++j) { u32x2 w; w.x = cvt_pk_bf16(v[j][0], v[j][1]); w.y = cvt_pk_bf16(v[j][2], v[j][3]); o8[64 * j] = w; }
+        for (int m0 = gw; m0 < M; m0 += 2 * NGW) {
+            const int m1 = m0 + NGW; const bool two = m1 < M; const int m1c = two ? m1 : m0;
+            const float* xrow0 = m0 < MP ? args.in[I_XP] + (size_t)m0 * D : args.in[I_XS] + (size_t)(m0 - MP) * D;
+            const float* xrow1 = m1c < MP ? args.in[I_XP] + (size_t)m1c * D : args.in[I_XS] + (size_t)(m1c - MP) * D;
+            const f32x4* xr0 = (const f32x4*)xrow0 + lane; const f32x4* xr1 = (const f32x4*)xrow1 + lane; f32x4 v0[4], v1[4]; float s0 = 0.f, s1 = 0.f;
+#pragma unroll
+            for (int j = 0; j < 4; ++j) { v0[j] = xr0[64 * j]; v1[j] = xr1[64 * j]; }
+#pragma unroll
+            for (int j = 0; j < 4; ++j) { s0 += (v0[j][0] * v0[j][0] + v0[j][1] * v0[j][1]) + (v0[j][2] * v0[j][2] + v0[j][3] * v0[j][3]);
+                                          s1 += (v1[j][0] * v1[j][0] + v1[j][1] * v1[j][1]) + (v1[j][2] * v1[j][2] + v1[j][3] * v1[j][3]); }
+#pragma unroll
+            for (int o = 1; o < 64; o <<= 1) { s0 += __shfl_xor(s0, o); s1 += __shfl_xor(s1, o); }
+            if (lane == 0) { rs1[m0] = rsqrtf(s0 * (1.0f / D) + EPS); if (two) rs1[m1] = rsqrtf(s1 * (1.0f / D) + EPS); }
+            u32x2* o0 = (u32x2*)(XB + (size_t)m0 * D) + lane; u32x2* o1 = (u32x2*)(XB + (size_t)m1c * D) + lane;
+#pragma unroll
+            for (int j = 0; j < 4; ++j) { u32x2 w; w.x = cvt_pk_bf16(v0[j][0], v0[j][1]); w.y = cvt_pk_bf16(v0[j][2], v0[j][3]); o0[64 * j] = w; }
+            if (two) {
+#pragma unroll
+                for (int j = 0; j < 4; ++j) { u32x2 w; w.x = cvt_pk_bf16(v1[j][0], v1[j][1]); w.y = cvt_pk_bf16(v1[j][2], v1[j][3]); o1[64 * j] = w; } }
         }
         for (int it = gw; it < 128 * 24; it += NGW) {
             const int b = it / 24, r = it % 24;
@@ -635,9 +681,18 @@
 
     if (IN(1)) for (int rep_ = 0; rep_ < REPS(1); ++rep_) {
         if (rep_) xcd_barrier(bar);
-        pg8::Gemm g{XB, Wi_t, M, DIN, D}; pg8::StaticOrder S; S.init(M, DIN, G, (int)blockIdx.x);
+        pg8::Gemm g{XB, Wi_t, M, DIN, D, D}; pg8::StaticOrder S; S.init(M, DIN, G, (int)blockIdx.x);
         EpiZ E{Z, rs1};
         pg8::gemm_phase<EpiZ, pg8::StaticOrder, true, true>(lds, g, S, E);
+        {
+            const int nun = (M / 256) * (DIN / 256), first = nun - G;
+            const int c0 = (first > 0 && first < G) ? first : 0, nhelp = G - c0;
+            if ((int)blockIdx.x >= c0) {
+                int tid = threadIdx.x; asm volatile("" : "+v"(tid)); const int lane = tid & 63, wave = __builtin_amdgcn_readfirstlane(tid >> 6);
+                LAS float* scr = (LAS float*)(lds + wave * 16384);
+                for (int it = ((int)blockIdx.x - c0) * 8 + wave; it < 16 * 32; it += nhelp * 8) p0_transpose_item(args.in[I_WOUT], D, D, Wo_t, nullptr, false, scr, it, lane);
+            }
+        }
     }
     SEAM(1);
 
@@ -693,13 +748,24 @@
             if (id < 2048) {
                 const int b = id >> 8, ck = (id & 255) >> 3, c = (id & 7) * 64 + lane; const size_t base = (size_t)b * 2048;
                 float carry = 0.f;
-                for (int k = 0; k < 4 * ck; ++k) { const size_t o = (base + 16 * k + 15) * DL + c; carry = PP[o] * carry + HL[o]; }
+                for (int k0 = 0; k0 < 4 * ck; k0 += 16) {
+                    float pa[16], ha[16];
+#pragma unroll
+                    for (int k = 0; k < 16; ++k) { const int kk = (k0 + k < 4 * ck) ? k0 + k : 0; const size_t o = (base + 16 * kk + 15) * DL + c; pa[k] = PP[o]; ha[k] = HL[o]; }
+#pragma unroll
+                    for (int k = 0; k < 16; ++k) if (k0 + k < 4 * ck) carry = pa[k] * carry + ha[k];
+                }
                 float h = 0.f;
-#pragma unroll 4
-                for (int t = 0; t < 64; ++t) { const size_t row = base + 64 * ck + t; const size_t o = row * DL + c;
-                    h = HL[o] + PP[o] * carry; if ((t & 15) == 15) carry = h;
-                    const float zg = bf_one(Z[row * DIN + 512 + c]);
-                    MIX[row * D + c] = (bf16_t)(cvt_pk_bf16(h * gelu_tanh(zg), 0.f) & 0xffffu); }
+#pragma unroll 1
+                for (int t0 = 0; t0 < 64; t0 += 16) {
+                    float pa[16], ha[16]; bf16_t za[16]; const size_t row0 = base + 64 * ck + t0;
+#pragma unroll
+                    for (int t = 0; t < 16; ++t) { const size_t o = (row0 + t) * DL + c; pa[t] = PP[o]; ha[t] = HL[o]; za[t] = Z[(row0 + t) * DIN + 512 + c]; }
+#pragma unroll
+                    for (int t = 0; t < 16; ++t) { h = ha[t] + pa[t] * carry;
+                        MIX[(row0 + t) * D + c] = (bf16_t)(cvt_pk_bf16(h * gelu_tanh(bf_one(za[t])), 0.f) & 0xffffu); }
+                    carry = h;
+                }
                 if (ck == 31) out[O_PH + b * 512 + c] = h;
             } else {
                 const int sid = id - 2048, b = sid >> 3, c = (sid & 7) * 64 + lane;
@@ -721,15 +787,28 @@
 
     if (IN(4)) for (int rep_ = 0; rep_ < REPS(4); ++rep_) {
         if (rep_) xcd_barrier(bar);
-        pg8::Gemm g{MIX, Wo_t, M, D, D}; pg8::StaticOrder S; S.init(M, D, G, (int)blockIdx.x);
+        pg8::Gemm g{MIX, Wo_t, M, D, D, D}; pg8::StaticOrder S; S.init(M, D, G, (int)blockIdx.x);
         EpiX1 E{args.in[I_XP], args.in[I_XS], out + O_Y, XB, rss2};
         pg8::gemm_phase<EpiX1, pg8::StaticOrder, true, true>(lds, g, S, E);
+        {
+            const int nun = (M / 256) * (D / 256), first = nun - G;
+            const int c0 = (first > 0 && first < G) ? first : 0, nhelp = G - c0;
+            if ((int)blockIdx.x >= c0) {
+                int tid = threadIdx.x; asm volatile("" : "+v"(tid)); const int lane = tid & 63, wave = __builtin_amdgcn_readfirstlane(tid >> 6);
+                LAS float* scr = (LAS float*)(lds + wave * 16384);
+                constexpr int I_WU = 16 * 192, I_WD = 48 * 32;
+                for (int it = ((int)blockIdx.x - c0) * 8 + wave; it < I_WU + I_WD; it += nhelp * 8) {
+                    if (it < I_WU) p0_transpose_item(args.in[I_UP], D, FF2, Wu_t, args.in[I_G2], true, scr, it, lane);
+                    else p0_transpose_item(args.in[I_DOWN], FF, D, Wd_t, nullptr, false, scr, it - I_WU, lane);
+                }
+            }
+        }
     }
     SEAM(4);
 
     if (IN(5)) for (int rep_ = 0; rep_ < REPS(5); ++rep_) {
         if (rep_) xcd_barrier(bar);
-        pg8::Gemm g{XB, Wu_t, M, FF2, D}; pg8::StaticOrder S; S.init(M, FF2, G, (int)blockIdx.x);
+        pg8::Gemm g{XB, Wu_t, M, FF2, D, D}; pg8::StaticOrder S; S.init(M, FF2, G, (int)blockIdx.x);
         EpiFfn E{ACT, rss2, args.in[I_FCW], args.in[I_FCB], args.in[I_SFFN], edge, out + O_PFFN, out + O_SFFN, lds + LDS_X};
         pg8::gemm_phase<EpiFfn, pg8::StaticOrder, true, true>(lds, g, S, E);
     }
@@ -757,9 +836,12 @@
 
     if (IN(7)) for (int rep_ = 0; rep_ < REPS(7); ++rep_) {
         if (rep_) xcd_barrier(bar);
-        pg8::Gemm g{ACT, Wd_t, M, D, FF}; pg8::StaticOrder S; S.init(M, D, G, (int)blockIdx.x);
-        EpiX2 E{out + O_Y};
-        pg8::gemm_phase<EpiX2, pg8::StaticOrder, true, true>(lds, g, S, E);
+        { pg8::Gemm g{ACT, Wd_t, MP, D, FF, FF}; pg8::StaticOrder S; S.init(MP, D, G, (int)blockIdx.x);
+          EpiX2 E{out + O_Y};
+          pg8::gemm_phase<EpiX2, pg8::StaticOrder, true, true>(lds, g, S, E); }
+        { pg8::Gemm g{ACT, Wd_t, MS, D, FF / KSPLIT, FF}; pg8::SplitOrder S{G, (int)blockIdx.x, KSPLIT, FF / KSPLIT};
+          EpiPart E{part};
+          pg8::gemm_phase<EpiPart, pg8::SplitOrder, true, true>(lds, g, S, E); }
     }
     SEAM(7);
 
@@ -772,7 +854,15 @@
         for (int m = gw; m < M; m += NGW) {
             f32x4* yr = (f32x4*)(out + O_Y + (size_t)m * D) + lane; f32x4 v[4]; float s = 0.f;
 #pragma unroll
-            for (int j = 0; j < 4; ++j) { v[j] = yr[64 * j]; s += (v[j][0] * v[j][0] + v[j][1] * v[j][1]) + (v[j][2] * v[j][2] + v[j][3] * v[j][3]); }
+            for (int j = 0; j < 4; ++j) v[j] = yr[64 * j];
+            if (m >= MP) {
+#pragma unroll
+                for (int ks = 0; ks < KSPLIT; ++ks) { const f32x4* pr = (const f32x4*)(part + ((size_t)ks * MS + (m - MP)) * D) + lane;
+#pragma unroll
+                    for (int j = 0; j < 4; ++j) v[j] += pr[64 * j]; }
+            }
+#pragma unroll
+            for (int j = 0; j < 4; ++j) s += (v[j][0] * v[j][0] + v[j][1] * v[j][1]) + (v[j][2] * v[j][2] + v[j][3] * v[j][3]);
             s = wave_sum(s); const float rstd = rsqrtf(s * (1.0f / D) + EPS);
 #pragma unroll
             for (int j = 0; j < 4; ++j) yr[64 * j] = v[j] * rstd * gf[j];
```

Result: faster. 726.6 us (-13.7%).
